# Performance work log

Hardware: AMD Instinct MI355X
Metric: run time of the kernel (lower is better)

## Reference

```python
"""Hybrid bidirectional encoder trunk (DEPTH layers) applied to two request batches with shared weights.

Each layer: pre-RMSNorm -> ONE combined input projection whose columns are partitioned into
[q | k | v | ssm-input | attention-gate | ssm-gate]. Branch A is a bidirectional S5-style MIMO
complex-diagonal state-space layer (32 groups of 16 channels, 64-dim complex state per group,
ZOH discretisation, associative scan forward and backward, sum of the two directions, + D*u, then
GELU and a GLU that projects to D_MODEL). Branch B is bidirectional grouped-query attention (16 q /
4 kv heads, head_dim 64) with per-head RMS-normalised q/k and 2-D axial rotary positions over the
token grid (row = t // GRID_W, col = t % GRID_W), swept in 128-query blocks, then projected to
D_MODEL. Branches are merged by per-channel sigmoid gates computed from the normalised input, then
one output projection adds to the residual. Then pre-RMSNorm squared-ReLU MLP (4*D_MODEL).

Inputs:  x_prompt (BATCH, SEQ, D_MODEL), x_sample (DEC_BATCH, DEC_SEQ, D_MODEL), weights stacked
         with a leading DEPTH axis.
Outputs: (y_prompt (BATCH, SEQ, D_MODEL), y_sample (DEC_BATCH, DEC_SEQ, D_MODEL)).
"""
import math
import jax, jax.numpy as jnp
from jax import lax

D_MODEL = 1024
BATCH = 16
SEQ = 4096
DEPTH = 2
DEC_BATCH = 2
DEC_SEQ = 8192

GRID_W = 64
N_Q_HEADS = 16
N_KV_HEADS = 4
HEAD_DIM = 64
Q_BLOCK = 128
ROPE_THETA = 10000.0
AXIS_DIM = HEAD_DIM // 2
Q_WIDTH = N_Q_HEADS * HEAD_DIM
KV_WIDTH = N_KV_HEADS * HEAD_DIM
SSM_WIDTH = 512
SSM_GROUP = 16
N_SSM_GROUPS = SSM_WIDTH // SSM_GROUP
SSM_STATE = 64
N_DIRECTIONS = 2
STEP_MIN = 1e-3
STEP_MAX = 1e-1
D_FF = 4 * D_MODEL
EPS = 1e-6
IN_WIDTH = Q_WIDTH + 2 * KV_WIDTH + SSM_WIDTH + 2 * D_MODEL
SPLIT_POINTS = (
    Q_WIDTH,
    Q_WIDTH + KV_WIDTH,
    Q_WIDTH + 2 * KV_WIDTH,
    Q_WIDTH + 2 * KV_WIDTH + SSM_WIDTH,
    Q_WIDTH + 2 * KV_WIDTH + SSM_WIDTH + D_MODEL,
)


def rms_norm(x, gain):
    xf = x.astype(jnp.float32)
    xf = xf * lax.rsqrt(jnp.mean(xf * xf, axis=-1, keepdims=True) + EPS)
    return (xf * gain.astype(jnp.float32)).astype(x.dtype)


def axial_rope_tables(seq_len):
    """cos/sin of shape (L, HEAD_DIM//2): first AXIS_DIM//2 pairs use the row index,
    the remaining pairs use the column index."""
    rows = seq_len // GRID_W
    row_idx = jnp.broadcast_to(jnp.arange(rows)[:, None], (rows, GRID_W)).reshape(seq_len)
    col_idx = jnp.broadcast_to(jnp.arange(GRID_W)[None, :], (rows, GRID_W)).reshape(seq_len)
    inv_freq = ROPE_THETA ** (-jnp.arange(0, AXIS_DIM, 2, dtype=jnp.float32) / AXIS_DIM)
    ang_r = row_idx.astype(jnp.float32)[:, None] * inv_freq[None, :]
    ang_c = col_idx.astype(jnp.float32)[:, None] * inv_freq[None, :]
    ang = jnp.concatenate([ang_r, ang_c], axis=-1)
    return jnp.cos(ang), jnp.sin(ang)


def apply_axial_rope(x, cos, sin):
    xf = x.astype(jnp.float32).reshape(*x.shape[:-1], HEAD_DIM // 2, 2)
    x1, x2 = xf[..., 0], xf[..., 1]
    c = cos[:, None, :]
    s = sin[:, None, :]
    out = jnp.stack([x1 * c - x2 * s, x1 * s + x2 * c], axis=-1).reshape(x.shape)
    return out.astype(x.dtype)


def gqa_attention(q, k, v):
    """Bidirectional GQA swept over 128-query blocks.
    q (B, L, Hq, Dh), k/v (B, L, Hkv, Dh) -> (B, L, Hq*Dh)."""
    b, l = q.shape[0], q.shape[1]
    rep = N_Q_HEADS // N_KV_HEADS
    n_blocks = l // Q_BLOCK
    qb = q.reshape(b, n_blocks, Q_BLOCK, N_KV_HEADS, rep, HEAD_DIM).transpose(1, 0, 2, 3, 4, 5)
    scale = HEAD_DIM ** -0.5

    def block(q_blk):
        s = jnp.einsum("bqgrd,bkgd->bgrqk", q_blk, k,
                       preferred_element_type=jnp.float32) * scale
        p = jax.nn.softmax(s, axis=-1)
        return jnp.einsum("bgrqk,bkgd->bqgrd", p.astype(v.dtype), v)

    o = lax.map(block, qb)
    return o.transpose(1, 0, 2, 3, 4, 5).reshape(b, l, Q_WIDTH)


def _linear_recurrence(e1, e2):
    a1, x1 = e1
    a2, x2 = e2
    return a1 * a2, a2 * x1 + x2


def s5_bidirectional(u, lam_re, lam_im, log_step, b_re, b_im, c_re, c_im, d_skip):
    """u (B, L, SSM_WIDTH); direction-stacked params: lam (2, G, P), log_step (2, G),
    b (2, G, P, 16), c (2, G, 16, P); d_skip (SSM_WIDTH,). Returns (B, L, SSM_WIDTH)."""
    bsz, l, _ = u.shape
    uf = u.astype(jnp.float32).reshape(bsz, l, N_SSM_GROUPS, SSM_GROUP)
    lam = lax.complex(lam_re.astype(jnp.float32), lam_im.astype(jnp.float32))
    step = jnp.exp(log_step.astype(jnp.float32))
    lam_bar = jnp.exp(lam * step[..., None])
    b = lax.complex(b_re.astype(jnp.float32), b_im.astype(jnp.float32))
    b_bar = ((lam_bar - 1.0) / lam)[..., None] * b
    c = lax.complex(c_re.astype(jnp.float32), c_im.astype(jnp.float32))

    def one_sequence(useq):
        ucx = useq.astype(jnp.complex64)
        outs = []
        for direction, rev in ((0, False), (1, True)):
            bu = jnp.einsum("gpc,lgc->lgp", b_bar[direction], ucx)
            a = jnp.broadcast_to(lam_bar[direction], bu.shape)
            _, h = lax.associative_scan(_linear_recurrence, (a, bu), reverse=rev, axis=0)
            outs.append(jnp.einsum("gcp,lgp->lgc", c[direction], h).real)
        return outs[0] + outs[1]

    y = lax.map(one_sequence, uf)
    y = y + d_skip.astype(jnp.float32).reshape(N_SSM_GROUPS, SSM_GROUP) * uf
    return y.reshape(bsz, l, SSM_WIDTH).astype(u.dtype)


def encoder_layer(x, cos, sin, norm_mix, w_in, q_norm, k_norm, w_attn_proj,
                  lam_re, lam_im, log_step, b_re, b_im, c_re, c_im, d_skip,
                  w_glu_a, w_glu_b, w_out, norm_mlp, w_ff1, w_ff2):
    bsz, l, _ = x.shape
    xn = rms_norm(x, norm_mix)
    proj = xn @ w_in
    q, k, v, u, g_attn, g_ssm = jnp.split(proj, SPLIT_POINTS, axis=-1)

    q = rms_norm(q.reshape(bsz, l, N_Q_HEADS, HEAD_DIM), q_norm)
    k = rms_norm(k.reshape(bsz, l, N_KV_HEADS, HEAD_DIM), k_norm)
    q = apply_axial_rope(q, cos, sin)
    k = apply_axial_rope(k, cos, sin)
    v = v.reshape(bsz, l, N_KV_HEADS, HEAD_DIM)
    attn_out = gqa_attention(q, k, v) @ w_attn_proj

    y = jax.nn.gelu(s5_bidirectional(u, lam_re, lam_im, log_step, b_re, b_im, c_re, c_im, d_skip))
    ssm_out = (y @ w_glu_a) * jax.nn.sigmoid(y @ w_glu_b)

    merged = jax.nn.sigmoid(g_attn) * attn_out + jax.nn.sigmoid(g_ssm) * ssm_out
    x = x + merged @ w_out

    h = rms_norm(x, norm_mlp)
    x = x + jnp.square(jax.nn.relu(h @ w_ff1)) @ w_ff2
    return x


def setup_inputs(seed: int = 0) -> dict:
    key = jax.random.key(seed)
    ks = jax.random.split(key, 24)
    f32 = jnp.float32

    def normal(k, shape, scale):
        return jax.random.normal(k, shape, f32) * scale

    n_idx = jnp.arange(SSM_STATE, dtype=f32)
    lam_shape = (DEPTH, N_DIRECTIONS, N_SSM_GROUPS, SSM_STATE)
    return {
        "x_prompt": jax.random.normal(ks[0], (BATCH, SEQ, D_MODEL), f32),
        "x_sample": jax.random.normal(ks[1], (DEC_BATCH, DEC_SEQ, D_MODEL), f32),
        "norm_mix": 1.0 + normal(ks[2], (DEPTH, D_MODEL), 0.02),
        "w_in": normal(ks[3], (DEPTH, D_MODEL, IN_WIDTH), D_MODEL ** -0.5),
        "q_norm": 1.0 + normal(ks[4], (DEPTH, HEAD_DIM), 0.02),
        "k_norm": 1.0 + normal(ks[5], (DEPTH, HEAD_DIM), 0.02),
        "w_attn_proj": normal(ks[6], (DEPTH, Q_WIDTH, D_MODEL), Q_WIDTH ** -0.5),
        "ssm_lambda_re": -0.5 + normal(ks[7], lam_shape, 0.01),
        "ssm_lambda_im": math.pi * n_idx + normal(ks[8], lam_shape, 0.01),
        "ssm_log_step": jax.random.uniform(ks[9], (DEPTH, N_DIRECTIONS, N_SSM_GROUPS), f32,
                                           math.log(STEP_MIN), math.log(STEP_MAX)),
        "ssm_b_re": normal(ks[10], (DEPTH, N_DIRECTIONS, N_SSM_GROUPS, SSM_STATE, SSM_GROUP), SSM_GROUP ** -0.5),
        "ssm_b_im": normal(ks[11], (DEPTH, N_DIRECTIONS, N_SSM_GROUPS, SSM_STATE, SSM_GROUP), SSM_GROUP ** -0.5),
        "ssm_c_re": normal(ks[12], (DEPTH, N_DIRECTIONS, N_SSM_GROUPS, SSM_GROUP, SSM_STATE), SSM_STATE ** -0.5),
        "ssm_c_im": normal(ks[13], (DEPTH, N_DIRECTIONS, N_SSM_GROUPS, SSM_GROUP, SSM_STATE), SSM_STATE ** -0.5),
        "ssm_d": normal(ks[14], (DEPTH, SSM_WIDTH), 1.0),
        "w_glu_a": normal(ks[15], (DEPTH, SSM_WIDTH, D_MODEL), SSM_WIDTH ** -0.5),
        "w_glu_b": normal(ks[16], (DEPTH, SSM_WIDTH, D_MODEL), SSM_WIDTH ** -0.5),
        "w_out": normal(ks[17], (DEPTH, D_MODEL, D_MODEL), D_MODEL ** -0.5),
        "norm_mlp": 1.0 + normal(ks[18], (DEPTH, D_MODEL), 0.02),
        "w_ff1": normal(ks[19], (DEPTH, D_MODEL, D_FF), D_MODEL ** -0.5),
        "w_ff2": normal(ks[20], (DEPTH, D_FF, D_MODEL), D_FF ** -0.5),
    }


def reference(x_prompt, x_sample, norm_mix, w_in, q_norm, k_norm, w_attn_proj,
              ssm_lambda_re, ssm_lambda_im, ssm_log_step, ssm_b_re, ssm_b_im,
              ssm_c_re, ssm_c_im, ssm_d, w_glu_a, w_glu_b, w_out, norm_mlp, w_ff1, w_ff2):
    def trunk(x):
        cos, sin = axial_rope_tables(x.shape[1])
        for i in range(DEPTH):
            x = encoder_layer(
                x, cos, sin, norm_mix[i], w_in[i], q_norm[i], k_norm[i], w_attn_proj[i],
                ssm_lambda_re[i], ssm_lambda_im[i], ssm_log_step[i], ssm_b_re[i], ssm_b_im[i],
                ssm_c_re[i], ssm_c_im[i], ssm_d[i], w_glu_a[i], w_glu_b[i], w_out[i],
                norm_mlp[i], w_ff1[i], w_ff2[i])
        return x

    y_prompt = trunk(x_prompt)
    y_sample = trunk(x_sample)
    return (y_prompt, y_sample)
```

## Files before the change

kernel.hip:

```cpp
#include <hip/hip_runtime.h>
#include <hip/hip_cooperative_groups.h>
#include <cstdio>
namespace cg = cooperative_groups;

typedef unsigned short u16;
typedef __attribute__((ext_vector_type(8))) short bf16x8;
typedef __attribute__((ext_vector_type(4))) float f32x4;
typedef __attribute__((ext_vector_type(16))) float f32x16;
typedef __attribute__((ext_vector_type(4))) unsigned u32x4;
typedef __attribute__((ext_vector_type(2))) unsigned u32x2;
typedef __attribute__((ext_vector_type(2))) float f32x2;
typedef __attribute__((ext_vector_type(2))) __bf16 bf16v2;

#define DI __device__ __forceinline__
#ifndef PROBE_MASK
#define PROBE_MASK 0
#endif
#ifndef N_LAUNCH_MODE
#define N_LAUNCH_MODE 1
#endif

constexpr int NT = 81920;
constexpr int NTP = 65536;
constexpr int NCH = 2560;
constexpr int ASTR = 768;
constexpr int NPHASE = 22;
constexpr int LDS_BYTES = 131072;

constexpr size_t MiB = 1ull << 20;
constexpr size_t WS_WT_IN = 0;
constexpr size_t WS_WT_AP = 16 * MiB;
constexpr size_t WS_WT_GA = 20 * MiB;
constexpr size_t WS_WT_GB = 22 * MiB;
constexpr size_t WS_WT_OUT = 24 * MiB;
constexpr size_t WS_WT_FF1 = 28 * MiB;
constexpr size_t WS_WT_FF2 = 44 * MiB;
constexpr size_t WS_W1T = 60 * MiB;
constexpr size_t WS_WYT = 76 * MiB;
constexpr size_t WS_LPOW = 124 * MiB;
constexpr size_t WS_BBAR = 127 * MiB;
constexpr size_t WS_KTAB = 128 * MiB;
constexpr size_t WS_ROPE = 132 * MiB;
constexpr size_t WS_XN = 133 * MiB;
constexpr size_t WS_BIG = 293 * MiB;
constexpr size_t WS_Q = WS_BIG;
constexpr size_t WS_K = WS_BIG + 160 * MiB;
constexpr size_t WS_VT = WS_BIG + 200 * MiB;
constexpr size_t WS_ASSM = WS_BIG + 240 * MiB;
constexpr size_t WS_S = WS_BIG + 360 * MiB;
constexpr size_t WS_Y = WS_BIG + 440 * MiB;
constexpr size_t WS_ATTO = WS_BIG + 520 * MiB;
constexpr size_t WS_FF = WS_BIG;
constexpr size_t WS_END = WS_BIG + 680 * MiB;

struct P {
  const float* in[21];
  float* out;
  unsigned char* ws;
  int ph_lo, ph_hi;
};

DI u16 f2bf(float f) { unsigned u = __float_as_uint(f); u += 0x7fffu + ((u >> 16) & 1u); return (u16)(u >> 16); }
DI float bf2f(u16 h) { return __uint_as_float(((unsigned)h) << 16); }
DI unsigned pk2(float a, float b) {
  f32x2 v; v[0] = a; v[1] = b;
  bf16v2 r = __builtin_convertvector(v, bf16v2);
  return __builtin_bit_cast(unsigned, r);
}
DI float sigmoidf_(float x) { return 1.0f / (1.0f + __expf(-x)); }
DI float gelu_tanh(float x) {
  float z = 0.7978845608028654f * (x + 0.044715f * x * x * x);
  float e = __expf(2.0f * z);
  return 0.5f * x * (2.0f - 2.0f / (e + 1.0f));
}


DI void sincos_d(double x, double* sn, double* cs) {
  const double TWO_PI_HI = 6.283185307179586232e+00, TWO_PI_LO = 2.449293598294706414e-16;
  double k = rint(x * 0.15915494309189534561);
  double r = (x - k * TWO_PI_HI) - k * TWO_PI_LO;
  r *= 0.25;
  double r2 = r * r;
  double s = 1.0, c = 1.0;
  s = 1.0 - r2 / (18.0 * 19.0);
  s = 1.0 - r2 / (16.0 * 17.0) * s;
  s = 1.0 - r2 / (14.0 * 15.0) * s;
  s = 1.0 - r2 / (12.0 * 13.0) * s;
  s = 1.0 - r2 / (10.0 * 11.0) * s;
  s = 1.0 - r2 / (8.0 * 9.0) * s;
  s = 1.0 - r2 / (6.0 * 7.0) * s;
  s = 1.0 - r2 / (4.0 * 5.0) * s;
  s = 1.0 - r2 / (2.0 * 3.0) * s;
  s *= r;
  c = 1.0 - r2 / (17.0 * 18.0);
  c = 1.0 - r2 / (15.0 * 16.0) * c;
  c = 1.0 - r2 / (13.0 * 14.0) * c;
  c = 1.0 - r2 / (11.0 * 12.0) * c;
  c = 1.0 - r2 / (9.0 * 10.0) * c;
  c = 1.0 - r2 / (7.0 * 8.0) * c;
  c = 1.0 - r2 / (5.0 * 6.0) * c;
  c = 1.0 - r2 / (3.0 * 4.0) * c;
  c = 1.0 - r2 / (1.0 * 2.0) * c;
  double s2 = 2.0 * s * c, c2 = c * c - s * s;
  *sn = 2.0 * s2 * c2; *cs = c2 * c2 - s2 * s2;
}

DI int opaque_tid() { int t = threadIdx.x; asm volatile("" : "+v"(t)); return t; }
DI const char* sgpr_ptr(const char* p) { asm("" : "+s"(p)); return p; }
#define WAIT_V(n) asm volatile("s_waitcnt vmcnt(" #n ")" ::: "memory")
#define WAIT_L(n) asm volatile("s_waitcnt lgkmcnt(" #n ")" ::: "memory")
#define BAR __builtin_amdgcn_s_barrier()
#define SCHED __builtin_amdgcn_sched_barrier(0)
#define GLDS(gp, lp) __builtin_amdgcn_global_load_lds((const unsigned*)(gp), (unsigned*)(lp), 16, 0, 0)

constexpr int GBK = 64, GHALF = 128, GHT = GHALF * GBK;
DI int lds_byte(int r, int c) {
  int st = (r >> 4) * 2 + (c >> 5), rr = r & 15, cc = c & 31, ob = rr * 64 + cc * 2;
  return st * 1024 + (ob ^ (((ob >> 9) & 1) << 5));
}
DI void stage_rc(int b, int& R, int& C) {
  int st = b / 1024, sb = b % 1024, swz = sb ^ (((sb >> 9) & 1) << 5);
  R = (st >> 1) * 16 + swz / 64; C = (st & 1) * 32 + (swz % 64) / 2;
}

typedef f32x4 AccT[2][2][4][2];

template <class Epi>
DI void gemm_tile(const u16* __restrict__ A, const u16* __restrict__ Bt, const int lda, const int ldb, const int K, Epi&& epi) {
  const int TID = opaque_tid();
  extern __shared__ __attribute__((aligned(16))) unsigned char smem[];
  u16* shm = (u16*)smem;
#define SA(b, h) (shm + ((b) * 2 + (h)) * GHT)
#define SB(b, h) (shm + (4 + (b) * 2 + (h)) * GHT)
  int R0, C0, R1, C1;
  stage_rc(TID * 16, R0, C0);
  stage_rc(TID * 16 + 8192, R1, C1);
  const unsigned voA0 = (unsigned)(R0 * lda + C0) * 2u, voA1 = (unsigned)(R1 * lda + C1) * 2u;
  const unsigned voB0 = (unsigned)(R0 * ldb + C0) * 2u, voB1 = (unsigned)(R1 * ldb + C1) * 2u;
  const int hA = GHALF * lda, hB = GHALF * ldb;
  const unsigned wid_u = __builtin_amdgcn_readfirstlane(TID >> 6);
#define STAGE_A(PTR, half, kt) do { const char* _g = sgpr_ptr((const char*)(A + (size_t)(half) * hA + (size_t)(kt) * GBK)); \
    char* _l = (char*)(PTR) + wid_u * 1024u; \
    GLDS(_g + voA0, _l); GLDS(_g + voA1, _l + 8192); } while (0)
#define STAGE_B(PTR, half, kt) do { const char* _g = sgpr_ptr((const char*)(Bt + (size_t)(half) * hB + (size_t)(kt) * GBK)); \
    char* _l = (char*)(PTR) + wid_u * 1024u; \
    GLDS(_g + voB0, _l); GLDS(_g + voB1, _l + 8192); } while (0)
#define LDA(dst, b, h) for (int m = 0; m < 4; ++m) for (int k = 0; k < 2; ++k) \
    dst[m][k] = *reinterpret_cast<const bf16x8*>((char*)SA(b, h) + lds_byte(wr * 64 + m * 16 + fr, k * 32 + fq * 8))
#define LDB(dst, b, h) for (int n = 0; n < 2; ++n) for (int k = 0; k < 2; ++k) \
    dst[n][k] = *reinterpret_cast<const bf16x8*>((char*)SB(b, h) + lds_byte(wc * 32 + n * 16 + fr, k * 32 + fq * 8))
#define MMA(ai, bj, At, Bq) do { __builtin_amdgcn_s_setprio(1); \
    for (int m = 0; m < 4; ++m) for (int n = 0; n < 2; ++n) for (int k = 0; k < 2; ++k) \
      acc[ai][bj][m][n] = __builtin_amdgcn_mfma_f32_16x16x32_bf16(At[m][k], Bq[n][k], acc[ai][bj][m][n], 0, 0, 0); \
    __builtin_amdgcn_s_setprio(0); } while (0)

  const int wid = TID >> 6, lane = TID & 63, wr = wid >> 2, wc = wid & 3, fr = lane & 15, fq = lane >> 4;
  AccT acc;
#pragma unroll
  for (int a = 0; a < 2; ++a)
#pragma unroll
    for (int b = 0; b < 2; ++b)
#pragma unroll
      for (int m = 0; m < 4; ++m)
#pragma unroll
        for (int n = 0; n < 2; ++n) acc[a][b][m][n] = f32x4{0.f, 0.f, 0.f, 0.f};
  bf16x8 At[4][2], B0[2][2], B1[2][2];
  const int nt = K / GBK;
  STAGE_B(SB(0, 0), 0, 0); STAGE_A(SA(0, 0), 0, 0);
  STAGE_B(SB(0, 1), 1, 0); STAGE_A(SA(0, 1), 1, 0);
  if (wr == 1) BAR;
  WAIT_V(4); BAR;
  STAGE_B(SB(1, 0), 0, 1); STAGE_A(SA(1, 0), 0, 1); STAGE_B(SB(1, 1), 1, 1);
  WAIT_V(6); BAR;
  for (int t = 0; t < nt - 2; t += 2) {
    LDB(B0, 0, 0); SCHED; LDA(At, 0, 0); STAGE_A(SA(1, 1), 1, t + 1);
    WAIT_L(8); BAR; WAIT_L(0); MMA(0, 0, At, B0); BAR; SCHED;
    LDB(B1, 0, 1); STAGE_B(SB(0, 0), 0, t + 2);
    BAR; WAIT_L(0); MMA(0, 1, At, B1); BAR;
    LDA(At, 0, 1); STAGE_A(SA(0, 0), 0, t + 2);
    BAR; WAIT_L(0); MMA(1, 0, At, B0); BAR; SCHED;
    STAGE_B(SB(0, 1), 1, t + 2);
    WAIT_V(6); BAR; MMA(1, 1, At, B1); BAR;
    LDB(B0, 1, 0); SCHED; LDA(At, 1, 0); STAGE_A(SA(0, 1), 1, t + 2);
    WAIT_L(8); BAR; WAIT_L(0); MMA(0, 0, At, B0); BAR; SCHED;
    LDB(B1, 1, 1); STAGE_B(SB(1, 0), 0, t + 3);
    BAR; WAIT_L(0); MMA(0, 1, At, B1); BAR;
    LDA(At, 1, 1); STAGE_A(SA(1, 0), 0, t + 3);
    BAR; WAIT_L(0); MMA(1, 0, At, B0); BAR; SCHED;
    STAGE_B(SB(1, 1), 1, t + 3);
    WAIT_V(6); BAR; MMA(1, 1, At, B1); BAR;
  }
  { LDB(B0, 0, 0); LDA(At, 0, 0); STAGE_A(SA(1, 1), 1, nt - 1);
    BAR; WAIT_L(0); MMA(0, 0, At, B0); BAR;
    LDB(B1, 0, 1); BAR; WAIT_L(0); MMA(0, 1, At, B1); BAR;
    LDA(At, 0, 1); WAIT_V(4); BAR; WAIT_L(0); MMA(1, 0, At, B0); MMA(1, 1, At, B1); BAR; }
  { LDB(B0, 1, 0); LDA(At, 1, 0); WAIT_V(2); BAR; WAIT_L(0); MMA(0, 0, At, B0); BAR;
    LDB(B1, 1, 1); WAIT_V(0); BAR; WAIT_L(0); MMA(0, 1, At, B1); BAR;
    LDA(At, 1, 1); BAR; WAIT_L(0); MMA(1, 0, At, B0); MMA(1, 1, At, B1); BAR; }
  if (wr == 0) BAR;
  epi(acc);
#undef SA
#undef SB
}

template <class F>
DI void epi_for(AccT& acc, F&& f) {
  const int TID = opaque_tid();
  const int _wid = TID >> 6, _lane = TID & 63, _wr = _wid >> 2, _wc = _wid & 3, _fr = _lane & 15, _fq = _lane >> 4;
#pragma unroll
  for (int _ai = 0; _ai < 2; ++_ai)
#pragma unroll
    for (int _bj = 0; _bj < 2; ++_bj)
#pragma unroll
      for (int _m = 0; _m < 4; ++_m)
#pragma unroll
        for (int _n = 0; _n < 2; ++_n)
          f(_ai * 128 + _wr * 64 + _m * 16 + _fq * 4, _bj * 128 + _wc * 32 + _n * 16 + _fr, acc[_ai][_bj][_m][_n]);
}

DI void tile_map(int w, int ntn, int& tm, int& tn) {
  int xcd = w & 7, r = w >> 3;
  tn = r % ntn; tm = (r / ntn) * 8 + xcd;
}

DI void transpose_tile(const float* __restrict__ src, int N, u16* __restrict__ dst, int K, int tk, int tn) {
  const int TID = opaque_tid();
  extern __shared__ __attribute__((aligned(16))) unsigned char smem[];
  float* tile = (float*)smem;
  const int t = TID;
  {
    int rk = t >> 3, cs = (t & 7) * 8;
    const float4* s = (const float4*)(src + (size_t)(tk * 64 + rk) * N + tn * 64 + cs);
    float4 a = s[0], b = s[1];
    float* d = tile + rk * 65 + cs;
    d[0] = a.x; d[1] = a.y; d[2] = a.z; d[3] = a.w; d[4] = b.x; d[5] = b.y; d[6] = b.z; d[7] = b.w;
  }
  __syncthreads();
  {
    int n = t >> 3, ks = (t & 7) * 8;
    u32x4 o;
    o[0] = pk2(tile[(ks + 0) * 65 + n], tile[(ks + 1) * 65 + n]);
    o[1] = pk2(tile[(ks + 2) * 65 + n], tile[(ks + 3) * 65 + n]);
    o[2] = pk2(tile[(ks + 4) * 65 + n], tile[(ks + 5) * 65 + n]);
    o[3] = pk2(tile[(ks + 6) * 65 + n], tile[(ks + 7) * 65 + n]);
    *(u32x4*)(dst + (size_t)(tn * 64 + n) * K + tk * 64 + ks) = o;
  }
  __syncthreads();
}

DI void phase_prep_a(const P& p) {
  const int TID = opaque_tid();
  const int bid = blockIdx.x, nb = gridDim.x;
  for (int w = bid; w < 7680; w += nb) {
    int layer = w / 3840, r = w % 3840;
    const float* src; u16* dst; int K, N, tl;
    if (r < 1024) { src = p.in[3] + (size_t)layer * 1024 * 4096; dst = (u16*)(p.ws + WS_WT_IN) + (size_t)layer * 4096 * 1024; K = 1024; N = 4096; tl = r; }
    else if (r < 1280) { src = p.in[6] + (size_t)layer * 1024 * 1024; dst = (u16*)(p.ws + WS_WT_AP) + (size_t)layer * 1024 * 1024; K = 1024; N = 1024; tl = r - 1024; }
    else if (r < 1408) { src = p.in[15] + (size_t)layer * 512 * 1024; dst = (u16*)(p.ws + WS_WT_GA) + (size_t)layer * 1024 * 512; K = 512; N = 1024; tl = r - 1280; }
    else if (r < 1536) { src = p.in[16] + (size_t)layer * 512 * 1024; dst = (u16*)(p.ws + WS_WT_GB) + (size_t)layer * 1024 * 512; K = 512; N = 1024; tl = r - 1408; }
    else if (r < 1792) { src = p.in[17] + (size_t)layer * 1024 * 1024; dst = (u16*)(p.ws + WS_WT_OUT) + (size_t)layer * 1024 * 1024; K = 1024; N = 1024; tl = r - 1536; }
    else if (r < 2816) { src = p.in[19] + (size_t)layer * 1024 * 4096; dst = (u16*)(p.ws + WS_WT_FF1) + (size_t)layer * 4096 * 1024; K = 1024; N = 4096; tl = r - 1792; }
    else { src = p.in[20] + (size_t)layer * 4096 * 1024; dst = (u16*)(p.ws + WS_WT_FF2) + (size_t)layer * 1024 * 4096; K = 4096; N = 1024; tl = r - 2816; }
    int ntn = N / 64;
    transpose_tile(src, N, dst, K, tl / ntn, tl % ntn);
  }
  const int gtid = bid * blockDim.x + TID, nth = nb * blockDim.x;
  float2* LP = (float2*)(p.ws + WS_LPOW);
  float2* BB = (float2*)(p.ws + WS_BBAR);
  for (int i = gtid; i < 8192; i += nth) {
    int lg = i >> 6;
    double step = exp((double)p.in[9][lg]);
    double lr = p.in[7][i], li = p.in[8][i];
    double zr = lr * step, zi = li * step;
    for (int tau = 0; tau <= 32; ++tau) {
      double e = exp(zr * tau), sn, cs;
      sincos_d(zi * tau, &sn, &cs);
      LP[(size_t)i * 33 + tau] = make_float2((float)(e * cs), (float)(e * sn));
    }
    double e = exp(zr), sn, cs;
    sincos_d(zi, &sn, &cs);
    double nr = e * cs - 1.0, ni = e * sn, den = lr * lr + li * li;
    double fr = (nr * lr + ni * li) / den, fi = (ni * lr - nr * li) / den;
    for (int ci = 0; ci < 16; ++ci) {
      double br = p.in[10][(size_t)i * 16 + ci], bi = p.in[11][(size_t)i * 16 + ci];
      BB[(size_t)i * 16 + ci] = make_float2((float)(fr * br - fi * bi), (float)(fr * bi + fi * br));
    }
  }
  float2* RP = (float2*)(p.ws + WS_ROPE);
  for (int i = gtid; i < 128 * 16; i += nth) {
    int pos = i >> 4, f = i & 15;
    double inv = exp(-(double)(2 * f) / 32.0 * 9.210340371976184);
    double sn, cs;
    sincos_d((double)pos * inv, &sn, &cs);
    RP[i] = make_float2((float)cs, (float)sn);
  }
}

DI void phase_prep_b(const P& p) {
  const int TID = opaque_tid();
  const int gtid = blockIdx.x * blockDim.x + TID, nth = gridDim.x * blockDim.x;
  const float2* LP = (const float2*)(p.ws + WS_LPOW);
  const float2* BB = (const float2*)(p.ws + WS_BBAR);
  float* KT = (float*)(p.ws + WS_KTAB);
  const float* cre = p.in[12];
  const float* cim = p.in[13];
  for (int i = gtid; i < (1 << 20); i += nth) {
    int ci = i & 15, co = (i >> 4) & 15, tau = (i >> 8) & 31, lg = i >> 13;
    float s = 0.f;
    for (int pp = 0; pp < 64; ++pp) {
      float cr = cre[(size_t)(lg * 16 + co) * 64 + pp], cI = cim[(size_t)(lg * 16 + co) * 64 + pp];
      float2 l = LP[(size_t)(lg * 64 + pp) * 33 + tau];
      float2 b = BB[(size_t)(lg * 64 + pp) * 16 + ci];
      float xr = l.x * b.x - l.y * b.y, xi = l.x * b.y + l.y * b.x;
      s += cr * xr - cI * xi;
    }
    KT[i] = s;
  }
  u16* W1 = (u16*)(p.ws + WS_W1T);
  for (int i = gtid; i < (1 << 23); i += nth) {
    int k = i & 511, n = (i >> 9) & 255, g = (i >> 17) & 31, layer = i >> 22;
    int dir = n >> 7, pp = (n >> 1) & 63, ri = n & 1, s = k >> 4, ci = k & 15;
    int e = dir ? s : 31 - s;
    int lg = (layer * 2 + dir) * 32 + g;
    float2 l = LP[(size_t)(lg * 64 + pp) * 33 + e];
    float2 b = BB[(size_t)(lg * 64 + pp) * 16 + ci];
    float v = ri ? (l.x * b.y + l.y * b.x) : (l.x * b.x - l.y * b.y);
    W1[i] = f2bf(v);
  }
  u16* WY = (u16*)(p.ws + WS_WYT);
  for (int i = gtid; i < (1 << 23); i += nth) {
    int kk = i & 255, n = (i >> 8) & 511, g = (i >> 17) & 31, layer = i >> 22;
    int t = n >> 4, co = n & 15, dir = kk >> 7, pp = (kk >> 1) & 63, ri = kk & 1;
    int e = dir ? 32 - t : t + 1;
    int lg = (layer * 2 + dir) * 32 + g;
    float cr = cre[(size_t)(lg * 16 + co) * 64 + pp], cI = cim[(size_t)(lg * 16 + co) * 64 + pp];
    float2 l = LP[(size_t)(lg * 64 + pp) * 33 + e];
    float v = ri ? -(cr * l.y + cI * l.x) : (cr * l.x - cI * l.y);
    WY[((size_t)((layer * 32 + g) * 512 + n)) * ASTR + 512 + kk] = f2bf(v);
  }
}

DI void phase_prep_c(const P& p) {
  const int TID = opaque_tid();
  const int gtid = blockIdx.x * blockDim.x + TID, nth = gridDim.x * blockDim.x;
  const float* KT = (const float*)(p.ws + WS_KTAB);
  u16* WY = (u16*)(p.ws + WS_WYT);
  for (int i = gtid; i < (1 << 21); i += nth) {
    int k8 = i & 63, n = (i >> 6) & 511, g = (i >> 15) & 31, layer = i >> 20;
    int t = n >> 4, co = n & 15, s = k8 >> 1, ci0 = (k8 & 1) * 8;
    int tau = t - s;
    float v[8];
    if (tau > 0) {
      const float* q = KT + ((((size_t)(layer * 2 + 0) * 32 + g) * 32 + tau) * 16 + co) * 16 + ci0;
#pragma unroll
      for (int j = 0; j < 8; ++j) v[j] = q[j];
    } else if (tau < 0) {
      const float* q = KT + ((((size_t)(layer * 2 + 1) * 32 + g) * 32 - tau) * 16 + co) * 16 + ci0;
#pragma unroll
      for (int j = 0; j < 8; ++j) v[j] = q[j];
    } else {
      const float* q0 = KT + ((((size_t)(layer * 2 + 0) * 32 + g) * 32) * 16 + co) * 16 + ci0;
      const float* q1 = KT + ((((size_t)(layer * 2 + 1) * 32 + g) * 32) * 16 + co) * 16 + ci0;
#pragma unroll
      for (int j = 0; j < 8; ++j) v[j] = q0[j] + q1[j];
    }
    u32x4 o;
    o[0] = pk2(v[0], v[1]); o[1] = pk2(v[2], v[3]); o[2] = pk2(v[4], v[5]); o[3] = pk2(v[6], v[7]);
    *(u32x4*)(WY + ((size_t)((layer * 32 + g) * 512 + n)) * ASTR + k8 * 8) = o;
  }
}

DI const float* xrow(const P& p, int layer, int tok) {
  if (layer == 0) return tok < NTP ? p.in[0] + (size_t)tok * 1024 : p.in[1] + (size_t)(tok - NTP) * 1024;
  return p.out + (size_t)tok * 1024;
}
DI void phase_norm(const P& p, const float* __restrict__ src0, const float* __restrict__ src1, const float* __restrict__ gain) {
  const int TID = opaque_tid();
  const int lane = TID & 63, wave = TID >> 6;
  u16* XN = (u16*)(p.ws + WS_XN);
  float4 g4[4];
#pragma unroll
  for (int i = 0; i < 4; ++i) g4[i] = *(const float4*)(gain + i * 256 + lane * 4);
  for (int tok = blockIdx.x * 8 + wave; tok < NT; tok += gridDim.x * 8) {
    const float* x = tok < NTP ? src0 + (size_t)tok * 1024 : src1 + (size_t)(tok - NTP) * 1024;
    float4 v[4];
    float ss = 0.f;
#pragma unroll
    for (int i = 0; i < 4; ++i) {
      v[i] = *(const float4*)(x + i * 256 + lane * 4);
      ss += v[i].x * v[i].x + v[i].y * v[i].y + v[i].z * v[i].z + v[i].w * v[i].w;
    }
#pragma unroll
    for (int o = 32; o >= 1; o >>= 1) ss += __shfl_xor(ss, o);
    float rstd = rsqrtf(ss * (1.0f / 1024.0f) + 1e-6f);
#pragma unroll
    for (int i = 0; i < 4; ++i) {
      u32x2 o;
      o[0] = pk2(v[i].x * rstd * g4[i].x, v[i].y * rstd * g4[i].y);
      o[1] = pk2(v[i].z * rstd * g4[i].z, v[i].w * rstd * g4[i].w);
      *(u32x2*)(XN + (size_t)tok * 1024 + i * 256 + lane * 4) = o;
    }
  }
}

DI void phase_scan(const P& p, int layer) {
  const int TID = opaque_tid();
  const int gtid = blockIdx.x * blockDim.x + TID, nth = gridDim.x * blockDim.x;
  const float2* LP = (const float2*)(p.ws + WS_LPOW);
  for (int i = gtid; i < 18 * 4096; i += nth) {
    int pp = i & 63, dir = (i >> 6) & 1, g = (i >> 7) & 31, seq = i >> 12;
    int c0 = seq < 16 ? seq * 128 : 2048 + (seq - 16) * 256;
    int nc = seq < 16 ? 128 : 256;
    float2 a = LP[(size_t)(((layer * 2 + dir) * 32 + g) * 64 + pp) * 33 + 32];
    const float2* S = (const float2*)(p.ws + WS_S) + ((size_t)(g * NCH + c0) * 256 + dir * 128 + pp * 2) / 2;
    unsigned* H = (unsigned*)((u16*)(p.ws + WS_ASSM) + (size_t)(g * NCH + c0) * ASTR + 512 + dir * 128 + pp * 2);
    float hr = 0.f, hi = 0.f;
    if (dir == 0) {
#pragma unroll 8
      for (int c = 0; c < nc; ++c) {
        H[(size_t)c * (ASTR / 2)] = pk2(hr, hi);
        float2 s = S[(size_t)c * 128];
        float nr = a.x * hr - a.y * hi + s.x;
        hi = a.x * hi + a.y * hr + s.y;
        hr = nr;
      }
    } else {
#pragma unroll 8
      for (int c = nc - 1; c >= 0; --c) {
        H[(size_t)c * (ASTR / 2)] = pk2(hr, hi);
        float2 s = S[(size_t)c * 128];
        float nr = a.x * hr - a.y * hi + s.x;
        hi = a.x * hi + a.y * hr + s.y;
        hr = nr;
      }
    }
  }
}

#define MFMA32(a, b, c) __builtin_amdgcn_mfma_f32_32x32x16_bf16((a), (b), (c), 0, 0, 0)
DI void attn_item(const P& p, int seq_start, int L, int head, int qb) {
  const int TID = opaque_tid();
  extern __shared__ __attribute__((aligned(16))) unsigned char smem[];
  const u16* Q = (const u16*)(p.ws + WS_Q);
  const u16* KB = (const u16*)(p.ws + WS_K);
  const u16* VT = (const u16*)(p.ws + WS_VT);
  u16* O = (u16*)(p.ws + WS_ATTO);
  const int tid = TID, wave = tid >> 6, lane = tid & 63, r = lane & 31, h = lane >> 5;
  const int kvh = head >> 2;
  const int q0 = seq_start + qb * 512 + wave * 64;
  bf16x8 qf[2][4];
#pragma unroll
  for (int nt = 0; nt < 2; ++nt)
#pragma unroll
    for (int ds = 0; ds < 4; ++ds)
      qf[nt][ds] = *(const bf16x8*)(Q + (size_t)(q0 + nt * 32 + r) * 1024 + head * 64 + ds * 16 + h * 8);
#pragma unroll
  for (int nt = 0; nt < 2; ++nt)
#pragma unroll
    for (int ds = 0; ds < 4; ++ds) asm volatile("" ::"v"(qf[nt][ds]));
  const int srow = tid >> 3, spos = tid & 7, scc = spos ^ ((srow >> 1) & 7);
  const u16* kg = KB + ((size_t)kvh * NT + seq_start + srow) * 64 + scc * 8;
  const u16* vg = VT + (size_t)(kvh * 64 + srow) * NT + seq_start + scc * 8;
  unsigned char* ldst = smem + tid * 16;
  const int nkt = L >> 6;
  const int pr = ((r >> 4) * 16) + (((r >> 2) & 1) * 8) + (((r >> 3) & 1) * 4) + (r & 3);
  int koff[4];
#pragma unroll
  for (int ds = 0; ds < 4; ++ds) koff[ds] = pr * 128 + (((ds * 2 + h) ^ ((pr >> 1) & 7)) << 4);
  const int vxh = ((r >> 1) & 7) >> 1;
  const int vbase = 8192 + r * 128 + ((h ^ ((r >> 1) & 1)) << 4);

  f32x16 o[2][2];
#pragma unroll
  for (int a = 0; a < 2; ++a)
#pragma unroll
    for (int b = 0; b < 2; ++b)
#pragma unroll
      for (int j = 0; j < 16; ++j) o[a][b][j] = 0.f;
  float mrun[2] = {0.f, 0.f}, lrun[2] = {0.f, 0.f};

  GLDS(kg, ldst); GLDS(vg, ldst + 8192);
  GLDS(kg + 64 * 64, ldst + 16384); GLDS(vg + 64, ldst + 16384 + 8192);
  int bcur = 0;
  for (int t = 0; t < nkt; ++t) {
    if (t + 1 < nkt) { WAIT_V(2); } else { WAIT_V(0); }
    BAR;
    if (t + 2 < nkt) {
      int bn = bcur + 2; if (bn >= 3) bn -= 3;
      GLDS(kg + (size_t)(t + 2) * 64 * 64, ldst + bn * 16384);
      GLDS(vg + (t + 2) * 64, ldst + bn * 16384 + 8192);
    }
    const unsigned char* kb = smem + bcur * 16384;
#pragma unroll 1
    for (int kt = 0; kt < 2; ++kt) {
      bf16x8 kf[4], vf[2][2];
#pragma unroll
      for (int ds = 0; ds < 4; ++ds) kf[ds] = *(const bf16x8*)(kb + koff[ds] + kt * 4096);
#pragma unroll
      for (int s2 = 0; s2 < 2; ++s2)
#pragma unroll
        for (int mt = 0; mt < 2; ++mt) vf[s2][mt] = *(const bf16x8*)(kb + vbase + (((kt * 2 + s2) ^ vxh) << 5) + mt * 4096);
      f32x16 sc[2];
#pragma unroll
      for (int nt = 0; nt < 2; ++nt)
#pragma unroll
        for (int j = 0; j < 16; ++j) sc[nt][j] = -mrun[nt];
#pragma unroll
      for (int ds = 0; ds < 4; ++ds)
#pragma unroll
        for (int nt = 0; nt < 2; ++nt) sc[nt] = MFMA32(kf[ds], qf[nt][ds], sc[nt]);
      float mx[2];
#pragma unroll
      for (int nt = 0; nt < 2; ++nt) {
        float m0 = sc[nt][0];
#pragma unroll
        for (int j = 1; j < 16; ++j) m0 = fmaxf(m0, sc[nt][j]);
        mx[nt] = m0;
      }
      if (__any((fabsf(mx[0]) > 16.0f) | (fabsf(mx[1]) > 16.0f))) {
#pragma unroll
        for (int nt = 0; nt < 2; ++nt) {
          const float mp = fmaxf(mx[nt], __shfl_xor(mx[nt], 32));
          const float dm = (fabsf(mp) > 12.0f) ? mp : 0.0f;
          const float alpha = __builtin_amdgcn_exp2f(-dm);
          mrun[nt] += dm;
          lrun[nt] *= alpha;
#pragma unroll
          for (int j = 0; j < 16; ++j) sc[nt][j] -= dm;
#pragma unroll
          for (int mt = 0; mt < 2; ++mt)
#pragma unroll
            for (int j = 0; j < 16; ++j) o[mt][nt][j] *= alpha;
        }
      }
#pragma unroll
      for (int nt = 0; nt < 2; ++nt) {
        float sum = 0.f;
#pragma unroll
        for (int j = 0; j < 16; ++j) { float pv = __builtin_amdgcn_exp2f(sc[nt][j]); sc[nt][j] = pv; sum += pv; }
        lrun[nt] += sum;
      }
#pragma unroll
      for (int s2 = 0; s2 < 2; ++s2) {
        bf16x8 pf[2];
#pragma unroll
        for (int nt = 0; nt < 2; ++nt) {
          u32x4 pk;
#pragma unroll
          for (int i = 0; i < 4; ++i) pk[i] = pk2(sc[nt][s2 * 8 + 2 * i], sc[nt][s2 * 8 + 2 * i + 1]);
          pf[nt] = __builtin_bit_cast(bf16x8, pk);
        }
#pragma unroll
        for (int mt = 0; mt < 2; ++mt)
#pragma unroll
          for (int nt = 0; nt < 2; ++nt) o[mt][nt] = MFMA32(vf[s2][mt], pf[nt], o[mt][nt]);
      }
    }
    bcur = bcur + 1; if (bcur >= 3) bcur = 0;
  }
#pragma unroll
  for (int nt = 0; nt < 2; ++nt) {
    float l = lrun[nt] + __shfl_xor(lrun[nt], 32);
    float inv = 1.0f / l;
    const int tok = q0 + nt * 32 + r;
#pragma unroll
    for (int mt = 0; mt < 2; ++mt)
#pragma unroll
      for (int jg = 0; jg < 4; ++jg) {
        u32x2 ov;
        ov[0] = pk2(o[mt][nt][jg * 4 + 0] * inv, o[mt][nt][jg * 4 + 1] * inv);
        ov[1] = pk2(o[mt][nt][jg * 4 + 2] * inv, o[mt][nt][jg * 4 + 3] * inv);
        *(u32x2*)(O + (size_t)tok * 1024 + head * 64 + mt * 32 + jg * 8 + h * 4) = ov;
      }
  }
  WAIT_L(0);
  BAR;
}


enum { EK_P1 = 0, EK_S, EK_Y, EK_M0, EK_M1, EK_M2, EK_M3, EK_M4, EK_OUT, EK_FF1, EK_FF2 };
struct Job {
  const u16* A; const u16* Bt;
  int lda, ldb, K, kind, tm, tn, layer;
};

DI void epi_p1(const P& p, const Job& jb, AccT& acc) {
  const int TID = opaque_tid();
  const int ft = jb.tm, tt = jb.tn, layer = jb.layer;
  u16* Q = (u16*)(p.ws + WS_Q);
  u16* KB = (u16*)(p.ws + WS_K);
  u16* VT = (u16*)(p.ws + WS_VT);
  u16* AS = (u16*)(p.ws + WS_ASSM);
  const float* qn = p.in[4] + layer * 64;
  const float* kn = p.in[5] + layer * 64;
  const float2* RP = (const float2*)(p.ws + WS_ROPE);
  const int wid = TID >> 6, lane = TID & 63, wr = wid >> 2, wc = wid & 3, fr = lane & 15, fq = lane >> 4;
#pragma unroll
  for (int ai = 0; ai < 2; ++ai) {
    const int fb = ft * 256 + ai * 128 + wr * 64;
#pragma unroll
    for (int bj = 0; bj < 2; ++bj)
#pragma unroll
      for (int n = 0; n < 2; ++n) {
        const int tok = tt * 256 + bj * 128 + wc * 32 + n * 16 + fr;
        if (ft < 5) {
          float ss = 0.f;
#pragma unroll
          for (int m = 0; m < 4; ++m)
#pragma unroll
            for (int j = 0; j < 4; ++j) { float a = acc[ai][bj][m][n][j]; ss += a * a; }
          ss += __shfl_xor(ss, 16);
          ss += __shfl_xor(ss, 32);
          float rstd = rsqrtf(ss * (1.0f / 64.0f) + 1e-6f);
          const float* gn = (ft < 4) ? qn : kn;
          if (ft < 4) rstd *= 0.125f * 1.4426950408889634f;
          const int pos = tok < NTP ? (tok & 4095) : ((tok - NTP) & 8191);
          const int prow = pos >> 6, pcol = pos & 63;
#pragma unroll
          for (int m = 0; m < 4; ++m) {
            const int d0 = m * 16 + fq * 4;
            const float4 g4 = *(const float4*)(gn + d0);
            float v0 = acc[ai][bj][m][n][0] * rstd * g4.x, v1 = acc[ai][bj][m][n][1] * rstd * g4.y;
            float v2 = acc[ai][bj][m][n][2] * rstd * g4.z, v3 = acc[ai][bj][m][n][3] * rstd * g4.w;
            const int i0 = (m & 1) * 8 + fq * 2;
            const float2* rp = RP + ((m < 2) ? prow : pcol) * 16 + i0;
            float2 cs0 = rp[0], cs1 = rp[1];
            u32x2 o;
            o[0] = pk2(v0 * cs0.x - v1 * cs0.y, v0 * cs0.y + v1 * cs0.x);
            o[1] = pk2(v2 * cs1.x - v3 * cs1.y, v2 * cs1.y + v3 * cs1.x);
            if (ft < 4) *(u32x2*)(Q + (size_t)tok * 1024 + fb + d0) = o;
            else *(u32x2*)(KB + ((size_t)((fb - 1024) >> 6) * NT + tok) * 64 + d0) = o;
          }
        } else if (ft == 5) {
          const int kvh = (fb - 1280) >> 6;
#pragma unroll
          for (int m = 0; m < 4; ++m)
#pragma unroll
            for (int j = 0; j < 4; ++j)
              VT[(size_t)(kvh * 64 + m * 16 + fq * 4 + j) * NT + tok] = f2bf(acc[ai][bj][m][n][j]);
        } else {
#pragma unroll
          for (int m = 0; m < 4; ++m) {
            const int g = ((fb - 1536) >> 4) + m;
            u32x2 o;
            o[0] = pk2(acc[ai][bj][m][n][0], acc[ai][bj][m][n][1]);
            o[1] = pk2(acc[ai][bj][m][n][2], acc[ai][bj][m][n][3]);
            *(u32x2*)(AS + ((size_t)g * NCH + (tok >> 5)) * ASTR + (tok & 31) * 16 + fq * 4) = o;
          }
        }
      }
  }
}

DI u32x2 ld8(const u16* q) { return *(const u32x2*)q; }
DI float bflo(unsigned u) { return __uint_as_float(u << 16); }
DI float bfhi(unsigned u) { return __uint_as_float(u & 0xffff0000u); }

DI void run_epilogue(const P& p, const Job& jb, AccT& acc) {
  const int tm = jb.tm, tn = jb.tn, layer = jb.layer;
  switch (jb.kind) {
    case EK_P1: epi_p1(p, jb, acc); break;
    case EK_S: {
      float* Sg = (float*)(p.ws + WS_S) + (size_t)tn * 256 * 256;
      epi_for(acc, [&](const int row0, const int col, const f32x4 v) {
        *(f32x4*)(Sg + (size_t)col * 256 + row0) = v;
      });
    } break;
    case EK_Y: {
      const int g = tn / 10;
      const u16* Ug = jb.Bt;
      u16* Y = (u16*)(p.ws + WS_Y);
      const float* dsk = p.in[14] + layer * 512 + g * 16;
      const int ch0 = (tn % 10) * 256;
      epi_for(acc, [&](const int row0, const int col, const f32x4 v) {
        const int r = tm * 256 + row0;
        const int t = r >> 4, co = r & 15;
        const f32x4 dv = *(const f32x4*)(dsk + co);
        const u32x2 u = ld8(Ug + (size_t)col * ASTR + r);
        u32x2 o;
        o[0] = pk2(gelu_tanh(v[0] + dv[0] * bflo(u[0])), gelu_tanh(v[1] + dv[1] * bfhi(u[0])));
        o[1] = pk2(gelu_tanh(v[2] + dv[2] * bflo(u[1])), gelu_tanh(v[3] + dv[3] * bfhi(u[1])));
        *(u32x2*)(Y + ((size_t)(ch0 + col) * 32 + t) * 512 + g * 16 + co) = o;
      });
    } break;
    case EK_M0: case EK_M1: case EK_M2: case EK_M3: case EK_M4: {
      u16* t1 = (u16*)(p.ws + WS_Q) + (size_t)tn * 256 * 1024 + tm * 256;
      u16* t2 = (u16*)(p.ws + WS_ASSM) + (size_t)tn * 256 * 1024 + tm * 256;
      const int kind = jb.kind;
      epi_for(acc, [&](const int row0, const int col, const f32x4 v) {
        const size_t o = (size_t)col * 1024 + row0;
        f32x4 r;
        if (kind == EK_M0 || kind == EK_M3) {
#pragma unroll
          for (int j = 0; j < 4; ++j) r[j] = sigmoidf_(v[j]);
        } else {
          const u32x2 a = ld8(t1 + o);
          const float a0 = bflo(a[0]), a1 = bfhi(a[0]), a2 = bflo(a[1]), a3 = bfhi(a[1]);
          if (kind == EK_M1) { r[0] = v[0] * a0; r[1] = v[1] * a1; r[2] = v[2] * a2; r[3] = v[3] * a3; }
          else if (kind == EK_M2) { r[0] = sigmoidf_(v[0]) * a0; r[1] = sigmoidf_(v[1]) * a1; r[2] = sigmoidf_(v[2]) * a2; r[3] = sigmoidf_(v[3]) * a3; }
          else {
            const u32x2 b = ld8(t2 + o);
            r[0] = bflo(b[0]) * v[0] + a0; r[1] = bfhi(b[0]) * v[1] + a1; r[2] = bflo(b[1]) * v[2] + a2; r[3] = bfhi(b[1]) * v[3] + a3;
          }
        }
        u32x2 w; w[0] = pk2(r[0], r[1]); w[1] = pk2(r[2], r[3]);
        if (kind == EK_M3) *(u32x2*)(t2 + o) = w; else *(u32x2*)(t1 + o) = w;
      });
    } break;
    case EK_OUT: {
      epi_for(acc, [&](const int row0, const int col, const f32x4 v) {
        const int tok = tn * 256 + col, c = tm * 256 + row0;
        const f32x4 x = *(const f32x4*)(xrow(p, layer, tok) + c);
        *(f32x4*)(p.out + (size_t)tok * 1024 + c) = x + v;
      });
    } break;
    case EK_FF1: {
      u16* f = (u16*)(p.ws + WS_FF) + (size_t)tn * 256 * 4096 + tm * 256;
      epi_for(acc, [&](const int row0, const int col, const f32x4 v) {
        const float a0 = fmaxf(v[0], 0.f), a1 = fmaxf(v[1], 0.f), a2 = fmaxf(v[2], 0.f), a3 = fmaxf(v[3], 0.f);
        u32x2 w; w[0] = pk2(a0 * a0, a1 * a1); w[1] = pk2(a2 * a2, a3 * a3);
        *(u32x2*)(f + (size_t)col * 4096 + row0) = w;
      });
    } break;
    case EK_FF2: {
      float* o = p.out + (size_t)tn * 256 * 1024 + tm * 256;
      epi_for(acc, [&](const int row0, const int col, const f32x4 v) {
        f32x4* q = (f32x4*)(o + (size_t)col * 1024 + row0);
        *q = *q + v;
      });
    } break;
  }
}

DI void make_job(const P& p, int layer, int s, int w, int step, Job& jb) {
  const u16* XN = (const u16*)(p.ws + WS_XN);
  jb.layer = layer;
  if (s == 1) {
    int g = w / 10;
    jb.A = (const u16*)(p.ws + WS_W1T) + ((size_t)layer * 32 + g) * 256 * 512;
    jb.Bt = (const u16*)(p.ws + WS_ASSM) + (size_t)w * 256 * ASTR;
    jb.lda = 512; jb.ldb = ASTR; jb.K = 512; jb.kind = EK_S; jb.tm = 0; jb.tn = w;
    return;
  }
  if (s == 3) {
    int gc = w >> 1, rt = w & 1, g = gc / 10;
    jb.A = (const u16*)(p.ws + WS_WYT) + (((size_t)layer * 32 + g) * 512 + rt * 256) * ASTR;
    jb.Bt = (const u16*)(p.ws + WS_ASSM) + (size_t)gc * 256 * ASTR;
    jb.lda = ASTR; jb.ldb = ASTR; jb.K = ASTR; jb.kind = EK_Y; jb.tm = rt; jb.tn = gc;
    return;
  }
  const int nft = (s == 0) ? 8 : (s == 7) ? 16 : 4;
  int tt, ft; tile_map(w, nft, tt, ft);
  jb.tm = ft; jb.tn = tt;
  jb.lda = 1024; jb.ldb = 1024; jb.K = 1024;
  if (s == 0) {
    jb.A = (const u16*)(p.ws + WS_WT_IN) + (size_t)layer * 4096 * 1024 + (size_t)ft * 256 * 1024;
    jb.Bt = XN + (size_t)tt * 256 * 1024; jb.kind = EK_P1;
  } else if (s == 4) {
    jb.kind = EK_M0 + step;
    if (step < 2) {
      jb.A = (const u16*)(p.ws + (step == 0 ? WS_WT_GB : WS_WT_GA)) + (size_t)layer * 1024 * 512 + (size_t)ft * 256 * 512;
      jb.Bt = (const u16*)(p.ws + WS_Y) + (size_t)tt * 256 * 512;
      jb.lda = 512; jb.ldb = 512; jb.K = 512;
    } else if (step < 4) {
      jb.A = (const u16*)(p.ws + WS_WT_IN) + (size_t)layer * 4096 * 1024 + (size_t)((step == 2 ? 3072 : 2048) + ft * 256) * 1024;
      jb.Bt = XN + (size_t)tt * 256 * 1024;
    } else {
      jb.A = (const u16*)(p.ws + WS_WT_AP) + (size_t)layer * 1024 * 1024 + (size_t)ft * 256 * 1024;
      jb.Bt = (const u16*)(p.ws + WS_ATTO) + (size_t)tt * 256 * 1024;
    }
  } else if (s == 5) {
    jb.A = (const u16*)(p.ws + WS_WT_OUT) + (size_t)layer * 1024 * 1024 + (size_t)ft * 256 * 1024;
    jb.Bt = (const u16*)(p.ws + WS_Q) + (size_t)tt * 256 * 1024; jb.kind = EK_OUT;
  } else if (s == 7) {
    jb.A = (const u16*)(p.ws + WS_WT_FF1) + (size_t)layer * 4096 * 1024 + (size_t)ft * 256 * 1024;
    jb.Bt = XN + (size_t)tt * 256 * 1024; jb.kind = EK_FF1;
  } else {
    jb.A = (const u16*)(p.ws + WS_WT_FF2) + (size_t)layer * 1024 * 4096 + (size_t)ft * 256 * 4096;
    jb.Bt = (const u16*)(p.ws + WS_FF) + (size_t)tt * 256 * 4096;
    jb.lda = 4096; jb.ldb = 4096; jb.K = 4096; jb.kind = EK_FF2;
  }
}

DI void phase_jobs(const P& p, int layer, int s) {
  int nitems, nsteps = 1, nattn = 0;
  switch (s) {
    case 0: nitems = 2560; break;
    case 1: nitems = 320; break;
    case 3: nitems = 3200; nattn = 2560; break;
    case 4: nitems = 1280; nsteps = 5; break;
    case 5: nitems = 1280; break;
    case 7: nitems = 5120; break;
    default: nitems = 1280; break;
  }
  for (int w = blockIdx.x; w < nitems; w += gridDim.x) {
    if (w < nattn) {
      int seq_start, L, head, qb;
      if (w < 512) {
        int xcd = w & 7, r = w >> 3;
        int seq = xcd >> 2, kvh = xcd & 3;
        seq_start = NTP + seq * 8192; L = 8192; head = kvh * 4 + (r >> 4); qb = r & 15;
      } else {
        int w2 = w - 512, xcd = w2 & 7, r = w2 >> 3;
        int grp = (r >> 5) * 8 + xcd, within = r & 31;
        int seq = grp >> 2, kvh = grp & 3;
        seq_start = seq * 4096; L = 4096; head = kvh * 4 + (within >> 3); qb = within & 7;
      }
      attn_item(p, seq_start, L, head, qb);
    } else {
      for (int step = 0; step < nsteps; ++step) {
        Job jb;
        make_job(p, layer, s, w - nattn, step, jb);
        gemm_tile(jb.A, jb.Bt, jb.lda, jb.ldb, jb.K, [&](AccT& acc) { run_epilogue(p, jb, acc); });
      }
    }
  }
}

DI void run_phase(const P& p, int ph) {
  if (ph == 0) { phase_prep_a(p); return; }
  if (ph == 1) { phase_prep_b(p); return; }
  if (ph == 2) { phase_prep_c(p); phase_norm(p, p.in[0], p.in[1], p.in[2]); return; }
  int layer = (ph - 3) / 10, s = (ph - 3) % 10;
  if (s == 2) phase_scan(p, layer);
  else if (s == 6) phase_norm(p, p.out, p.out + (size_t)NTP * 1024, p.in[18] + layer * 1024);
  else if (s == 9) phase_norm(p, p.out, p.out + (size_t)NTP * 1024, p.in[2] + (layer + 1) * 1024);
  else phase_jobs(p, layer, s);
}

__global__ void __launch_bounds__(512, 2) mega_coop(P p) {
  cg::grid_group grid = cg::this_grid();
  for (int ph = p.ph_lo; ph < p.ph_hi; ++ph) {
    run_phase(p, ph);
#if PROBE_MASK
    {
      const int s_ = ph < 3 ? -1 : (ph - 3) % 10;
      bool rep = false;
      if ((PROBE_MASK & 1) && s_ == 3) rep = true;
      if ((PROBE_MASK & 2) && (s_ == 0 || s_ == 4 || s_ == 7)) rep = true;
      if ((PROBE_MASK & 4) && (ph < 3 || s_ == 1 || s_ == 2 || s_ == 6 || s_ == 9)) rep = true;
      if (rep) run_phase(p, ph);
    }
#endif
    if (ph + 1 < p.ph_hi) grid.sync();
  }
}
#if N_LAUNCH_MODE == 0
__global__ void __launch_bounds__(512, 2) mega_one(P p) {
  run_phase(p, p.ph_lo);
}
#endif

extern "C" void kernel_launch(void* const* d_in, const int* in_sizes, int n_in, void* d_out, int out_size, void* d_ws, size_t ws_size,
                              hipStream_t stream) {
  static int grid = 0;
  if (grid == 0) {
    if (n_in != 21 || ws_size < WS_END) { fprintf(stderr, "kernel_launch: unexpected n_in %d / ws_size %zu (need %zu)\n", n_in, ws_size, (size_t)WS_END); grid = -1; return; }
    int dev = 0, cus = 0, per_cu = 0;
    hipGetDevice(&dev);
    hipDeviceGetAttribute(&cus, hipDeviceAttributeMultiprocessorCount, dev);
    hipFuncSetAttribute((const void*)mega_coop, hipFuncAttributeMaxDynamicSharedMemorySize, LDS_BYTES);
#if N_LAUNCH_MODE == 0
    hipFuncSetAttribute((const void*)mega_one, hipFuncAttributeMaxDynamicSharedMemorySize, LDS_BYTES);
#endif
    hipOccupancyMaxActiveBlocksPerMultiprocessor(&per_cu, (const void*)mega_coop, 512, LDS_BYTES);
    if (per_cu < 1) { fprintf(stderr, "kernel_launch: occupancy query says %d blocks/CU\n", per_cu); per_cu = 1; }
    (void)hipGetLastError();
    grid = cus * 1;
  }
  if (grid < 0) return;
  P p{};
  for (int i = 0; i < 21; ++i) p.in[i] = (const float*)d_in[i];
  p.out = (float*)d_out;
  p.ws = (unsigned char*)d_ws;
#if N_LAUNCH_MODE == 1
  p.ph_lo = 0; p.ph_hi = NPHASE;
  void* args[] = {&p};
  hipError_t e = hipLaunchCooperativeKernel((const void*)mega_coop, dim3(grid), dim3(512), args, LDS_BYTES, stream);
  if (e != hipSuccess) fprintf(stderr, "cooperative launch failed: %s (grid %d)\n", hipGetErrorString(e), grid);
#else
  for (int ph = 0; ph < NPHASE; ++ph) {
    p.ph_lo = ph; p.ph_hi = ph + 1;
    hipLaunchKernelGGL(mega_one, dim3(grid), dim3(512), LDS_BYTES, stream, p);
  }
#endif
}
```

Baseline: 11.59 ms.

## Fold RMSNorm gains into weights and defer row scaling to GEMM epilogues

Removes the two standalone RMSNorm phases per layer, which cuts the phase count and grid syncs from 22 to 19. The norm gains are folded into the transposed W_in and W_ff1 weights during prep. Per-token sum-of-squares are written by the residual-add epilogues and applied as a row scale in the consuming GEMM epilogues. Epilogues are restructured to stage the accumulators through swizzled LDS and write 8-wide vectorized outputs, with Q/K/V/U split into separate epilogue kinds and V computed with swapped operands. It also changes the FF and Y buffer layouts to blocked tiles and adds probe and stagger-sleep knobs; in exchange, the un-normalized activations are stored in bf16 before scaling, which may change precision.

```diff
diff --git a/kernel.hip b/kernel.hip
--- a/kernel.hip
+++ b/kernel.hip
@@ -16,6 +16,9 @@
 #ifndef PROBE_MASK
 #define PROBE_MASK 0
 #endif
+#ifndef STAGGER_SLEEP
+#define STAGGER_SLEEP 0
+#endif
 #ifndef N_LAUNCH_MODE
 #define N_LAUNCH_MODE 1
 #endif
@@ -24,8 +27,8 @@
 constexpr int NTP = 65536;
 constexpr int NCH = 2560;
 constexpr int ASTR = 768;
-constexpr int NPHASE = 22;
-constexpr int LDS_BYTES = 131072;
+constexpr int NPHASE = 19;
+constexpr int LDS_BYTES = 131072 + 1024;
 
 constexpr size_t MiB = 1ull << 20;
 constexpr size_t WS_WT_IN = 0;
@@ -41,8 +44,9 @@
 constexpr size_t WS_BBAR = 127 * MiB;
 constexpr size_t WS_KTAB = 128 * MiB;
 constexpr size_t WS_ROPE = 132 * MiB;
-constexpr size_t WS_XN = 133 * MiB;
-constexpr size_t WS_BIG = 293 * MiB;
+constexpr size_t WS_SSQ = 133 * MiB;
+constexpr size_t WS_XN = 135 * MiB;
+constexpr size_t WS_BIG = 295 * MiB;
 constexpr size_t WS_Q = WS_BIG;
 constexpr size_t WS_K = WS_BIG + 160 * MiB;
 constexpr size_t WS_VT = WS_BIG + 200 * MiB;
@@ -126,7 +130,7 @@
 typedef f32x4 AccT[2][2][4][2];
 
 template <class Epi>
-DI void gemm_tile(const u16* __restrict__ A, const u16* __restrict__ Bt, const int lda, const int ldb, const int K, Epi&& epi) {
+DI void gemm_tile(const u16* __restrict__ A, const u16* __restrict__ Bt, const int lda, const int ldb, const int gsB, const int tmB, const int K, Epi&& epi) {
   const int TID = opaque_tid();
   extern __shared__ __attribute__((aligned(16))) unsigned char smem[];
   u16* shm = (u16*)smem;
@@ -136,13 +140,13 @@
   stage_rc(TID * 16, R0, C0);
   stage_rc(TID * 16 + 8192, R1, C1);
   const unsigned voA0 = (unsigned)(R0 * lda + C0) * 2u, voA1 = (unsigned)(R1 * lda + C1) * 2u;
-  const unsigned voB0 = (unsigned)(R0 * ldb + C0) * 2u, voB1 = (unsigned)(R1 * ldb + C1) * 2u;
+  const unsigned voB0 = (unsigned)(R0 * ldb + (C0 & 15) + (C0 >> 4) * gsB) * 2u, voB1 = (unsigned)(R1 * ldb + (C1 & 15) + (C1 >> 4) * gsB) * 2u;
   const int hA = GHALF * lda, hB = GHALF * ldb;
   const unsigned wid_u = __builtin_amdgcn_readfirstlane(TID >> 6);
 #define STAGE_A(PTR, half, kt) do { const char* _g = sgpr_ptr((const char*)(A + (size_t)(half) * hA + (size_t)(kt) * GBK)); \
     char* _l = (char*)(PTR) + wid_u * 1024u; \
     GLDS(_g + voA0, _l); GLDS(_g + voA1, _l + 8192); } while (0)
-#define STAGE_B(PTR, half, kt) do { const char* _g = sgpr_ptr((const char*)(Bt + (size_t)(half) * hB + (size_t)(kt) * GBK)); \
+#define STAGE_B(PTR, half, kt) do { const char* _g = sgpr_ptr((const char*)(Bt + (size_t)(half) * hB + (tmB ? (size_t)((((kt) >> 2) << 16) + (((kt) & 3) << 6)) : (size_t)(kt) * (size_t)(4 * gsB)))); \
     char* _l = (char*)(PTR) + wid_u * 1024u; \
     GLDS(_g + voB0, _l); GLDS(_g + voB1, _l + 8192); } while (0)
 #define LDA(dst, b, h) for (int m = 0; m < 4; ++m) for (int k = 0; k < 2; ++k) \
@@ -223,7 +227,7 @@
   tn = r % ntn; tm = (r / ntn) * 8 + xcd;
 }
 
-DI void transpose_tile(const float* __restrict__ src, int N, u16* __restrict__ dst, int K, int tk, int tn) {
+DI void transpose_tile(const float* __restrict__ src, int N, u16* __restrict__ dst, int K, int tk, int tn, const float* __restrict__ gain) {
   const int TID = opaque_tid();
   extern __shared__ __attribute__((aligned(16))) unsigned char smem[];
   float* tile = (float*)smem;
@@ -232,6 +236,7 @@
     int rk = t >> 3, cs = (t & 7) * 8;
     const float4* s = (const float4*)(src + (size_t)(tk * 64 + rk) * N + tn * 64 + cs);
     float4 a = s[0], b = s[1];
+    if (gain) { const float gk = gain[tk * 64 + rk]; a.x *= gk; a.y *= gk; a.z *= gk; a.w *= gk; b.x *= gk; b.y *= gk; b.z *= gk; b.w *= gk; }
     float* d = tile + rk * 65 + cs;
     d[0] = a.x; d[1] = a.y; d[2] = a.z; d[3] = a.w; d[4] = b.x; d[5] = b.y; d[6] = b.z; d[7] = b.w;
   }
@@ -253,18 +258,18 @@
   const int bid = blockIdx.x, nb = gridDim.x;
   for (int w = bid; w < 7680; w += nb) {
     int layer = w / 3840, r = w % 3840;
-    const float* src; u16* dst; int K, N, tl;
-    if (r < 1024) { src = p.in[3] + (size_t)layer * 1024 * 4096; dst = (u16*)(p.ws + WS_WT_IN) + (size_t)layer * 4096 * 1024; K = 1024; N = 4096; tl = r; }
+    const float* src; u16* dst; int K, N, tl; const float* gain = nullptr;
+    if (r < 1024) { src = p.in[3] + (size_t)layer * 1024 * 4096; dst = (u16*)(p.ws + WS_WT_IN) + (size_t)layer * 4096 * 1024; K = 1024; N = 4096; tl = r; gain = p.in[2] + layer * 1024; }
     else if (r < 1280) { src = p.in[6] + (size_t)layer * 1024 * 1024; dst = (u16*)(p.ws + WS_WT_AP) + (size_t)layer * 1024 * 1024; K = 1024; N = 1024; tl = r - 1024; }
     else if (r < 1408) { src = p.in[15] + (size_t)layer * 512 * 1024; dst = (u16*)(p.ws + WS_WT_GA) + (size_t)layer * 1024 * 512; K = 512; N = 1024; tl = r - 1280; }
     else if (r < 1536) { src = p.in[16] + (size_t)layer * 512 * 1024; dst = (u16*)(p.ws + WS_WT_GB) + (size_t)layer * 1024 * 512; K = 512; N = 1024; tl = r - 1408; }
     else if (r < 1792) { src = p.in[17] + (size_t)layer * 1024 * 1024; dst = (u16*)(p.ws + WS_WT_OUT) + (size_t)layer * 1024 * 1024; K = 1024; N = 1024; tl = r - 1536; }
-    else if (r < 2816) { src = p.in[19] + (size_t)layer * 1024 * 4096; dst = (u16*)(p.ws + WS_WT_FF1) + (size_t)layer * 4096 * 1024; K = 1024; N = 4096; tl = r - 1792; }
+    else if (r < 2816) { src = p.in[19] + (size_t)layer * 1024 * 4096; dst = (u16*)(p.ws + WS_WT_FF1) + (size_t)layer * 4096 * 1024; K = 1024; N = 4096; tl = r - 1792; gain = p.in[18] + layer * 1024; }
     else { src = p.in[20] + (size_t)layer * 4096 * 1024; dst = (u16*)(p.ws + WS_WT_FF2) + (size_t)layer * 1024 * 4096; K = 4096; N = 1024; tl = r - 2816; }
     int ntn = N / 64;
-    transpose_tile(src, N, dst, K, tl / ntn, tl % ntn);
-  }
-  const int gtid = bid * blockDim.x + TID, nth = nb * blockDim.x;
+    transpose_tile(src, N, dst, K, tl / ntn, tl % ntn, gain);
+  }
+  const int gtid = bid * 512 + TID, nth = nb * 512;
   float2* LP = (float2*)(p.ws + WS_LPOW);
   float2* BB = (float2*)(p.ws + WS_BBAR);
   for (int i = gtid; i < 8192; i += nth) {
@@ -298,7 +303,7 @@
 
 DI void phase_prep_b(const P& p) {
   const int TID = opaque_tid();
-  const int gtid = blockIdx.x * blockDim.x + TID, nth = gridDim.x * blockDim.x;
+  const int gtid = blockIdx.x * 512 + TID, nth = gridDim.x * 512;
   const float2* LP = (const float2*)(p.ws + WS_LPOW);
   const float2* BB = (const float2*)(p.ws + WS_BBAR);
   float* KT = (float*)(p.ws + WS_KTAB);
@@ -342,7 +347,14 @@
 
 DI void phase_prep_c(const P& p) {
   const int TID = opaque_tid();
-  const int gtid = blockIdx.x * blockDim.x + TID, nth = gridDim.x * blockDim.x;
+#if PROBE_MASK & 64
+  {
+    u32x4* dst = (u32x4*)(p.ws + WS_FF);
+    u32x4 z; z[0] = 1; z[1] = 2; z[2] = 3; z[3] = 4;
+    for (unsigned i = blockIdx.x * 512 + TID; i < 640u * 65536u; i += gridDim.x * 512) { z[0] = i * 2654435761u; z[1] = z[0] ^ (i << 7); z[2] = z[1] * 40503u + i; z[3] = z[2] ^ z[0]; dst[i] = z; }
+  }
+#endif
+  const int gtid = blockIdx.x * 512 + TID, nth = gridDim.x * 512;
   const float* KT = (const float*)(p.ws + WS_KTAB);
   u16* WY = (u16*)(p.ws + WS_WYT);
   for (int i = gtid; i < (1 << 21); i += nth) {
@@ -374,13 +386,11 @@
   if (layer == 0) return tok < NTP ? p.in[0] + (size_t)tok * 1024 : p.in[1] + (size_t)(tok - NTP) * 1024;
   return p.out + (size_t)tok * 1024;
 }
-DI void phase_norm(const P& p, const float* __restrict__ src0, const float* __restrict__ src1, const float* __restrict__ gain) {
+DI void phase_convert(const P& p, const float* __restrict__ src0, const float* __restrict__ src1) {
   const int TID = opaque_tid();
   const int lane = TID & 63, wave = TID >> 6;
   u16* XN = (u16*)(p.ws + WS_XN);
-  float4 g4[4];
-#pragma unroll
-  for (int i = 0; i < 4; ++i) g4[i] = *(const float4*)(gain + i * 256 + lane * 4);
+  float* SSQ = (float*)(p.ws + WS_SSQ);
   for (int tok = blockIdx.x * 8 + wave; tok < NT; tok += gridDim.x * 8) {
     const float* x = tok < NTP ? src0 + (size_t)tok * 1024 : src1 + (size_t)(tok - NTP) * 1024;
     float4 v[4];
@@ -392,12 +402,12 @@
     }
 #pragma unroll
     for (int o = 32; o >= 1; o >>= 1) ss += __shfl_xor(ss, o);
-    float rstd = rsqrtf(ss * (1.0f / 1024.0f) + 1e-6f);
+    if (lane < 4) SSQ[(size_t)lane * NT + tok] = lane == 0 ? ss : 0.f;
 #pragma unroll
     for (int i = 0; i < 4; ++i) {
       u32x2 o;
-      o[0] = pk2(v[i].x * rstd * g4[i].x, v[i].y * rstd * g4[i].y);
-      o[1] = pk2(v[i].z * rstd * g4[i].z, v[i].w * rstd * g4[i].w);
+      o[0] = pk2(v[i].x, v[i].y);
+      o[1] = pk2(v[i].z, v[i].w);
       *(u32x2*)(XN + (size_t)tok * 1024 + i * 256 + lane * 4) = o;
     }
   }
@@ -405,7 +415,7 @@
 
 DI void phase_scan(const P& p, int layer) {
   const int TID = opaque_tid();
-  const int gtid = blockIdx.x * blockDim.x + TID, nth = gridDim.x * blockDim.x;
+  const int gtid = blockIdx.x * 512 + TID, nth = gridDim.x * 512;
   const float2* LP = (const float2*)(p.ws + WS_LPOW);
   for (int i = gtid; i < 18 * 4096; i += nth) {
     int pp = i & 63, dir = (i >> 6) & 1, g = (i >> 7) & 31, seq = i >> 12;
@@ -438,8 +448,11 @@
 }
 
 #define MFMA32(a, b, c) __builtin_amdgcn_mfma_f32_32x32x16_bf16((a), (b), (c), 0, 0, 0)
-DI void attn_item(const P& p, int seq_start, int L, int head, int qb) {
+DI void attn_item(const P& pin, int seq_start, int L, int head, int qb) {
   const int TID = opaque_tid();
+  struct { unsigned char* ws; } p;
+  p.ws = pin.ws;
+  asm volatile("" : "+s"(p.ws));
   extern __shared__ __attribute__((aligned(16))) unsigned char smem[];
   const u16* Q = (const u16*)(p.ws + WS_Q);
   const u16* KB = (const u16*)(p.ws + WS_K);
@@ -578,163 +591,221 @@
 }
 
 
-enum { EK_P1 = 0, EK_S, EK_Y, EK_M0, EK_M1, EK_M2, EK_M3, EK_M4, EK_OUT, EK_FF1, EK_FF2 };
+enum { EK_Q = 0, EK_K, EK_V, EK_U, EK_S, EK_Y, EK_M0, EK_M1, EK_M2, EK_M3, EK_M4, EK_OUT, EK_FF1, EK_FF2 };
 struct Job {
   const u16* A; const u16* Bt;
-  int lda, ldb, K, kind, tm, tn, layer;
+  int lda, ldb, gsB, tmB, K, kind, tm, tn, layer;
 };
 
-DI void epi_p1(const P& p, const Job& jb, AccT& acc) {
+DI void stage_acc(AccT& acc, unsigned char* smem, const int tid, const int linear = 0) {
+  const int wid = tid >> 6, lane = tid & 63, wr = wid >> 2, wc = wid & 3, fr = lane & 15, fq = lane >> 4;
+#if PROBE_MASK
+  if (linear) {
+    int k = 0;
+#pragma unroll
+    for (int ai = 0; ai < 2; ++ai)
+#pragma unroll
+      for (int bj = 0; bj < 2; ++bj)
+#pragma unroll
+        for (int m = 0; m < 4; ++m)
+#pragma unroll
+          for (int n = 0; n < 2; ++n) {
+            u32x2 w;
+            w[0] = pk2(acc[ai][bj][m][n][0], acc[ai][bj][m][n][1]);
+            w[1] = pk2(acc[ai][bj][m][n][2], acc[ai][bj][m][n][3]);
+            *(u32x2*)(smem + tid * 8 + k * 4096) = w;
+            ++k;
+          }
+    return;
+  }
+#endif
+#pragma unroll
+  for (int ai = 0; ai < 2; ++ai)
+#pragma unroll
+    for (int bj = 0; bj < 2; ++bj)
+#pragma unroll
+      for (int m = 0; m < 4; ++m)
+#pragma unroll
+        for (int n = 0; n < 2; ++n) {
+          const int col = bj * 128 + wc * 32 + n * 16 + fr;
+          const int row0 = ai * 128 + wr * 64 + m * 16 + fq * 4;
+          u32x2 w;
+          w[0] = pk2(acc[ai][bj][m][n][0], acc[ai][bj][m][n][1]);
+          w[1] = pk2(acc[ai][bj][m][n][2], acc[ai][bj][m][n][3]);
+          *(u32x2*)(smem + col * 512 + (((row0 >> 3) ^ (col & 31)) << 4) + ((row0 & 4) << 1)) = w;
+        }
+}
+DI void unpack8(const u32x4 u, float* f) {
+#pragma unroll
+  for (int i = 0; i < 4; ++i) { f[2 * i] = __uint_as_float(u[i] << 16); f[2 * i + 1] = __uint_as_float(u[i] & 0xffff0000u); }
+}
+DI u32x4 pack8(const float* f) {
+  u32x4 o;
+#pragma unroll
+  for (int i = 0; i < 4; ++i) o[i] = pk2(f[2 * i], f[2 * i + 1]);
+  return o;
+}
+
+DI float tok_rstd(const unsigned char* ws, int tok) {
+  const float* q = (const float*)(ws + WS_SSQ) + tok;
+  return rsqrtf((q[0] + q[NT] + q[2 * NT] + q[3 * (size_t)NT]) * (1.0f / 1024.0f) + 1e-6f);
+}
+DI void run_epilogue(const P& pin, const Job& jb, AccT& acc) {
+  extern __shared__ __attribute__((aligned(16))) unsigned char smem[];
   const int TID = opaque_tid();
-  const int ft = jb.tm, tt = jb.tn, layer = jb.layer;
-  u16* Q = (u16*)(p.ws + WS_Q);
-  u16* KB = (u16*)(p.ws + WS_K);
-  u16* VT = (u16*)(p.ws + WS_VT);
-  u16* AS = (u16*)(p.ws + WS_ASSM);
-  const float* qn = p.in[4] + layer * 64;
-  const float* kn = p.in[5] + layer * 64;
-  const float2* RP = (const float2*)(p.ws + WS_ROPE);
-  const int wid = TID >> 6, lane = TID & 63, wr = wid >> 2, wc = wid & 3, fr = lane & 15, fq = lane >> 4;
-#pragma unroll
-  for (int ai = 0; ai < 2; ++ai) {
-    const int fb = ft * 256 + ai * 128 + wr * 64;
-#pragma unroll
-    for (int bj = 0; bj < 2; ++bj)
-#pragma unroll
-      for (int n = 0; n < 2; ++n) {
-        const int tok = tt * 256 + bj * 128 + wc * 32 + n * 16 + fr;
-        if (ft < 5) {
-          float ss = 0.f;
-#pragma unroll
-          for (int m = 0; m < 4; ++m)
-#pragma unroll
-            for (int j = 0; j < 4; ++j) { float a = acc[ai][bj][m][n][j]; ss += a * a; }
-          ss += __shfl_xor(ss, 16);
-          ss += __shfl_xor(ss, 32);
-          float rstd = rsqrtf(ss * (1.0f / 64.0f) + 1e-6f);
-          const float* gn = (ft < 4) ? qn : kn;
-          if (ft < 4) rstd *= 0.125f * 1.4426950408889634f;
-          const int pos = tok < NTP ? (tok & 4095) : ((tok - NTP) & 8191);
-          const int prow = pos >> 6, pcol = pos & 63;
-#pragma unroll
-          for (int m = 0; m < 4; ++m) {
-            const int d0 = m * 16 + fq * 4;
-            const float4 g4 = *(const float4*)(gn + d0);
-            float v0 = acc[ai][bj][m][n][0] * rstd * g4.x, v1 = acc[ai][bj][m][n][1] * rstd * g4.y;
-            float v2 = acc[ai][bj][m][n][2] * rstd * g4.z, v3 = acc[ai][bj][m][n][3] * rstd * g4.w;
-            const int i0 = (m & 1) * 8 + fq * 2;
-            const float2* rp = RP + ((m < 2) ? prow : pcol) * 16 + i0;
-            float2 cs0 = rp[0], cs1 = rp[1];
-            u32x2 o;
-            o[0] = pk2(v0 * cs0.x - v1 * cs0.y, v0 * cs0.y + v1 * cs0.x);
-            o[1] = pk2(v2 * cs1.x - v3 * cs1.y, v2 * cs1.y + v3 * cs1.x);
-            if (ft < 4) *(u32x2*)(Q + (size_t)tok * 1024 + fb + d0) = o;
-            else *(u32x2*)(KB + ((size_t)((fb - 1024) >> 6) * NT + tok) * 64 + d0) = o;
-          }
-        } else if (ft == 5) {
-          const int kvh = (fb - 1280) >> 6;
-#pragma unroll
-          for (int m = 0; m < 4; ++m)
-#pragma unroll
-            for (int j = 0; j < 4; ++j)
-              VT[(size_t)(kvh * 64 + m * 16 + fq * 4 + j) * NT + tok] = f2bf(acc[ai][bj][m][n][j]);
+  P p = pin;
+  asm volatile("" : "+s"(p.ws), "+s"(p.out));
+  const int tm = jb.tm, tn = jb.tn, layer = jb.layer & 255, kind = jb.kind;
+  const int nit = (jb.layer & 256) ? 8 : (jb.layer & 512) ? 1 : (jb.layer & 1024) ? 0 : 16;
+#if PROBE_MASK
+  if (kind == -1) return;
+  if (kind == -3) {
+    u32x4 z; z[0] = acc[0][0][0][0][0] > 1e30f ? 1u : 0u; z[1] = 2; z[2] = 3; z[3] = 4;
+    for (int it = 0; it < 16; ++it) {
+      const int q = it * 512 + TID;
+      *(u32x4*)((u16*)(p.ws + WS_FF) + (size_t)(tn * 256 + (q >> 5)) * 4096 + tm * 256 + (q & 31) * 8) = z;
+    }
+    return;
+  }
+#endif
+  if (kind == EK_S) {
+    float* Sg = (float*)(p.ws + WS_S) + (size_t)tn * 256 * 256;
+    epi_for(acc, [&](const int row0, const int col, const f32x4 v) { *(f32x4*)(Sg + (size_t)col * 256 + row0) = v; });
+    return;
+  }
+#if PROBE_MASK
+  if (jb.layer & 16384) { if (acc[1][1][3][1][3] == 12345.678f) smem[TID] = 1; }
+  if (!(jb.layer & 2048))
+  for (int rep = (jb.layer & 8192) ? 4 : 1; rep > 0; --rep)
+#endif
+  stage_acc(acc, smem, TID, (jb.layer & 4096) ? 1 : 0);
+  float* lrs = (float*)(smem + 131072);
+  if ((kind <= EK_U || kind == EK_M2 || kind == EK_M3 || kind == EK_FF1) && TID < 256) lrs[TID] = tok_rstd(p.ws, tn * 256 + TID);
+  __syncthreads();
+#pragma unroll 2
+  for (int it = 0; it < nit; ++it) {
+    const int q = it * 512 + TID;
+    int col = q >> 5, c = q & 31;
+    if (kind == EK_U) { col = (q >> 1) & 255; c = ((q >> 9) << 1) | (q & 1); }
+    const u32x4 sv = *(const u32x4*)(smem + col * 512 + ((c ^ (col & 31)) << 4));
+    float f[8], r[8];
+    unpack8(sv, f);
+#if PROBE_MASK
+    if (kind == -2) { if (f[0] > 1e30f) *(u32x4*)(p.ws + WS_FF) = sv; continue; }
+#endif
+    switch (kind) {
+      case EK_Q: case EK_K: {
+        const int tok = tn * 256 + col, hl = c >> 3, d0 = (c & 7) * 8;
+        const float tr = lrs[col];
+        float ss = 0.f;
+#pragma unroll
+        for (int i = 0; i < 8; ++i) { f[i] *= tr; ss += f[i] * f[i]; }
+        ss += __shfl_xor(ss, 1); ss += __shfl_xor(ss, 2); ss += __shfl_xor(ss, 4);
+        float rstd = rsqrtf(ss * (1.0f / 64.0f) + 1e-6f);
+        if (kind == EK_Q) rstd *= 0.125f * 1.4426950408889634f;
+        const float* gn = (kind == EK_Q ? p.in[4] : p.in[5]) + layer * 64 + d0;
+        const f32x4 g0 = *(const f32x4*)gn, g1 = *(const f32x4*)(gn + 4);
+        const int pos = tok < NTP ? (tok & 4095) : ((tok - NTP) & 8191);
+        const int i0 = (c & 7) * 4;
+        const float* rp = (const float*)(p.ws + WS_ROPE) + 2 * ((i0 < 16) ? (pos >> 6) * 16 + i0 : (pos & 63) * 16 + i0 - 16);
+        const f32x4 cs0 = *(const f32x4*)rp, cs1 = *(const f32x4*)(rp + 4);
+        const float x0 = f[0] * rstd * g0[0], x1 = f[1] * rstd * g0[1], x2 = f[2] * rstd * g0[2], x3 = f[3] * rstd * g0[3];
+        const float x4 = f[4] * rstd * g1[0], x5 = f[5] * rstd * g1[1], x6 = f[6] * rstd * g1[2], x7 = f[7] * rstd * g1[3];
+        r[0] = x0 * cs0[0] - x1 * cs0[1]; r[1] = x0 * cs0[1] + x1 * cs0[0];
+        r[2] = x2 * cs0[2] - x3 * cs0[3]; r[3] = x2 * cs0[3] + x3 * cs0[2];
+        r[4] = x4 * cs1[0] - x5 * cs1[1]; r[5] = x4 * cs1[1] + x5 * cs1[0];
+        r[6] = x6 * cs1[2] - x7 * cs1[3]; r[7] = x6 * cs1[3] + x7 * cs1[2];
+        u16* dst = (kind == EK_Q) ? (u16*)(p.ws + WS_Q) + (size_t)tok * 1024 + (tm * 4 + hl) * 64 + d0
+                                  : (u16*)(p.ws + WS_K) + ((size_t)hl * NT + tok) * 64 + d0;
+        *(u32x4*)dst = pack8(r);
+      } break;
+      case EK_V: {
+        {
+          const int tok0 = tn * 256 + c * 8;
+#pragma unroll
+          for (int i = 0; i < 8; ++i) r[i] = f[i] * lrs[c * 8 + i];
+          *(u32x4*)((u16*)(p.ws + WS_VT) + (size_t)col * NT + tok0) = pack8(r);
+        }
+      } break;
+      case EK_U: {
+        const int tok = tn * 256 + col, g = (tm - 6) * 16 + (c >> 1);
+        const float tr = lrs[col];
+#pragma unroll
+        for (int i = 0; i < 8; ++i) r[i] = f[i] * tr;
+        *(u32x4*)((u16*)(p.ws + WS_ASSM) + ((size_t)g * NCH + (tok >> 5)) * ASTR + (tok & 31) * 16 + (c & 1) * 8) = pack8(r);
+      } break;
+      case EK_Y: {
+        const int g = tn / 10, ch = (tn % 10) * 256 + col, r0 = tm * 256 + c * 8;
+        const u32x4 uu = *(const u32x4*)((const u16*)(p.ws + WS_ASSM) + ((size_t)g * NCH + ch) * ASTR + r0);
+        float u[8];
+        unpack8(uu, u);
+        const float* dsk = p.in[14] + layer * 512 + g * 16 + (c & 1) * 8;
+        const f32x4 d0 = *(const f32x4*)dsk, d1 = *(const f32x4*)(dsk + 4);
+#pragma unroll
+        for (int i = 0; i < 4; ++i) { r[i] = gelu_tanh(f[i] + d0[i] * u[i]); r[4 + i] = gelu_tanh(f[4 + i] + d1[i] * u[4 + i]); }
+        *(u32x4*)((u16*)(p.ws + WS_Y) + (size_t)g * NT * 16 + (size_t)ch * 512 + r0) = pack8(r);
+      } break;
+      case EK_M0: case EK_M1: case EK_M2: case EK_M3: case EK_M4: {
+        const size_t o = (size_t)(tn * 256 + col) * 1024 + tm * 256 + c * 8;
+        u16* t1 = (u16*)(p.ws + WS_Q) + o;
+        u16* t2 = (u16*)(p.ws + WS_ASSM) + o;
+        if (kind == EK_M2 || kind == EK_M3) {
+          const float tr = lrs[col];
+#pragma unroll
+          for (int i = 0; i < 8; ++i) f[i] *= tr;
+        }
+        if (kind == EK_M0 || kind == EK_M3) {
+#pragma unroll
+          for (int i = 0; i < 8; ++i) r[i] = sigmoidf_(f[i]);
         } else {
-#pragma unroll
-          for (int m = 0; m < 4; ++m) {
-            const int g = ((fb - 1536) >> 4) + m;
-            u32x2 o;
-            o[0] = pk2(acc[ai][bj][m][n][0], acc[ai][bj][m][n][1]);
-            o[1] = pk2(acc[ai][bj][m][n][2], acc[ai][bj][m][n][3]);
-            *(u32x2*)(AS + ((size_t)g * NCH + (tok >> 5)) * ASTR + (tok & 31) * 16 + fq * 4) = o;
+          float a[8];
+          unpack8(*(const u32x4*)t1, a);
+          if (kind == EK_M1) {
+#pragma unroll
+            for (int i = 0; i < 8; ++i) r[i] = f[i] * a[i];
+          } else if (kind == EK_M2) {
+#pragma unroll
+            for (int i = 0; i < 8; ++i) r[i] = sigmoidf_(f[i]) * a[i];
+          } else {
+            float b[8];
+            unpack8(*(const u32x4*)t2, b);
+#pragma unroll
+            for (int i = 0; i < 8; ++i) r[i] = b[i] * f[i] + a[i];
           }
         }
-      }
-  }
-}
-
-DI u32x2 ld8(const u16* q) { return *(const u32x2*)q; }
-DI float bflo(unsigned u) { return __uint_as_float(u << 16); }
-DI float bfhi(unsigned u) { return __uint_as_float(u & 0xffff0000u); }
-
-DI void run_epilogue(const P& p, const Job& jb, AccT& acc) {
-  const int tm = jb.tm, tn = jb.tn, layer = jb.layer;
-  switch (jb.kind) {
-    case EK_P1: epi_p1(p, jb, acc); break;
-    case EK_S: {
-      float* Sg = (float*)(p.ws + WS_S) + (size_t)tn * 256 * 256;
-      epi_for(acc, [&](const int row0, const int col, const f32x4 v) {
-        *(f32x4*)(Sg + (size_t)col * 256 + row0) = v;
-      });
-    } break;
-    case EK_Y: {
-      const int g = tn / 10;
-      const u16* Ug = jb.Bt;
-      u16* Y = (u16*)(p.ws + WS_Y);
-      const float* dsk = p.in[14] + layer * 512 + g * 16;
-      const int ch0 = (tn % 10) * 256;
-      epi_for(acc, [&](const int row0, const int col, const f32x4 v) {
-        const int r = tm * 256 + row0;
-        const int t = r >> 4, co = r & 15;
-        const f32x4 dv = *(const f32x4*)(dsk + co);
-        const u32x2 u = ld8(Ug + (size_t)col * ASTR + r);
-        u32x2 o;
-        o[0] = pk2(gelu_tanh(v[0] + dv[0] * bflo(u[0])), gelu_tanh(v[1] + dv[1] * bfhi(u[0])));
-        o[1] = pk2(gelu_tanh(v[2] + dv[2] * bflo(u[1])), gelu_tanh(v[3] + dv[3] * bfhi(u[1])));
-        *(u32x2*)(Y + ((size_t)(ch0 + col) * 32 + t) * 512 + g * 16 + co) = o;
-      });
-    } break;
-    case EK_M0: case EK_M1: case EK_M2: case EK_M3: case EK_M4: {
-      u16* t1 = (u16*)(p.ws + WS_Q) + (size_t)tn * 256 * 1024 + tm * 256;
-      u16* t2 = (u16*)(p.ws + WS_ASSM) + (size_t)tn * 256 * 1024 + tm * 256;
-      const int kind = jb.kind;
-      epi_for(acc, [&](const int row0, const int col, const f32x4 v) {
-        const size_t o = (size_t)col * 1024 + row0;
-        f32x4 r;
-        if (kind == EK_M0 || kind == EK_M3) {
-#pragma unroll
-          for (int j = 0; j < 4; ++j) r[j] = sigmoidf_(v[j]);
-        } else {
-          const u32x2 a = ld8(t1 + o);
-          const float a0 = bflo(a[0]), a1 = bfhi(a[0]), a2 = bflo(a[1]), a3 = bfhi(a[1]);
-          if (kind == EK_M1) { r[0] = v[0] * a0; r[1] = v[1] * a1; r[2] = v[2] * a2; r[3] = v[3] * a3; }
-          else if (kind == EK_M2) { r[0] = sigmoidf_(v[0]) * a0; r[1] = sigmoidf_(v[1]) * a1; r[2] = sigmoidf_(v[2]) * a2; r[3] = sigmoidf_(v[3]) * a3; }
-          else {
-            const u32x2 b = ld8(t2 + o);
-            r[0] = bflo(b[0]) * v[0] + a0; r[1] = bfhi(b[0]) * v[1] + a1; r[2] = bflo(b[1]) * v[2] + a2; r[3] = bfhi(b[1]) * v[3] + a3;
-          }
-        }
-        u32x2 w; w[0] = pk2(r[0], r[1]); w[1] = pk2(r[2], r[3]);
-        if (kind == EK_M3) *(u32x2*)(t2 + o) = w; else *(u32x2*)(t1 + o) = w;
-      });
-    } break;
-    case EK_OUT: {
-      epi_for(acc, [&](const int row0, const int col, const f32x4 v) {
-        const int tok = tn * 256 + col, c = tm * 256 + row0;
-        const f32x4 x = *(const f32x4*)(xrow(p, layer, tok) + c);
-        *(f32x4*)(p.out + (size_t)tok * 1024 + c) = x + v;
-      });
-    } break;
-    case EK_FF1: {
-      u16* f = (u16*)(p.ws + WS_FF) + (size_t)tn * 256 * 4096 + tm * 256;
-      epi_for(acc, [&](const int row0, const int col, const f32x4 v) {
-        const float a0 = fmaxf(v[0], 0.f), a1 = fmaxf(v[1], 0.f), a2 = fmaxf(v[2], 0.f), a3 = fmaxf(v[3], 0.f);
-        u32x2 w; w[0] = pk2(a0 * a0, a1 * a1); w[1] = pk2(a2 * a2, a3 * a3);
-        *(u32x2*)(f + (size_t)col * 4096 + row0) = w;
-      });
-    } break;
-    case EK_FF2: {
-      float* o = p.out + (size_t)tn * 256 * 1024 + tm * 256;
-      epi_for(acc, [&](const int row0, const int col, const f32x4 v) {
-        f32x4* q = (f32x4*)(o + (size_t)col * 1024 + row0);
-        *q = *q + v;
-      });
-    } break;
-  }
-}
-
-DI void make_job(const P& p, int layer, int s, int w, int step, Job& jb) {
+        *(u32x4*)(kind == EK_M3 ? t2 : t1) = pack8(r);
+      } break;
+      case EK_OUT: case EK_FF2: {
+        const int tok = tn * 256 + col, cc = tm * 256 + c * 8;
+        const float* x = (kind == EK_OUT) ? xrow(p, layer, tok) + cc : p.out + (size_t)tok * 1024 + cc;
+        float* o = p.out + (size_t)tok * 1024 + cc;
+        const f32x4 x0 = *(const f32x4*)x, x1 = *(const f32x4*)(x + 4);
+        f32x4 o0, o1;
+        float ss = 0.f;
+#pragma unroll
+        for (int i = 0; i < 4; ++i) { o0[i] = x0[i] + f[i]; o1[i] = x1[i] + f[4 + i]; r[i] = o0[i]; r[4 + i] = o1[i]; ss += o0[i] * o0[i] + o1[i] * o1[i]; }
+        *(f32x4*)o = o0; *(f32x4*)(o + 4) = o1;
+        *(u32x4*)((u16*)(p.ws + WS_XN) + (size_t)tok * 1024 + cc) = pack8(r);
+        ss += __shfl_xor(ss, 1); ss += __shfl_xor(ss, 2); ss += __shfl_xor(ss, 4); ss += __shfl_xor(ss, 8); ss += __shfl_xor(ss, 16);
+        if (c == 0) ((float*)(p.ws + WS_SSQ))[(size_t)tm * NT + tok] = ss;
+      } break;
+      case EK_FF1: {
+        const float tr = lrs[col];
+#pragma unroll
+        for (int i = 0; i < 8; ++i) { const float a = fmaxf(f[i] * tr, 0.f); r[i] = a * a; }
+        *(u32x4*)((u16*)(p.ws + WS_FF) + ((size_t)(tn * 16 + tm) << 16) + col * 256 + c * 8) = pack8(r);
+      } break;
+    }
+  }
+  __syncthreads();
+}
+
+DI void make_job(const P& pin, int layer, int s, int w, int step, Job& jb) {
+  struct { unsigned char* ws; } p;
+  p.ws = pin.ws;
+  asm volatile("" : "+s"(p.ws));
   const u16* XN = (const u16*)(p.ws + WS_XN);
-  jb.layer = layer;
+  jb.layer = layer; jb.gsB = 16; jb.tmB = 0;
   if (s == 1) {
     int g = w / 10;
     jb.A = (const u16*)(p.ws + WS_W1T) + ((size_t)layer * 32 + g) * 256 * 512;
@@ -749,19 +820,21 @@
     jb.lda = ASTR; jb.ldb = ASTR; jb.K = ASTR; jb.kind = EK_Y; jb.tm = rt; jb.tn = gc;
     return;
   }
-  const int nft = (s == 0) ? 8 : (s == 7) ? 16 : 4;
+  const int nft = (s == 0) ? 8 : (s == 6) ? 16 : 4;
   int tt, ft; tile_map(w, nft, tt, ft);
   jb.tm = ft; jb.tn = tt;
   jb.lda = 1024; jb.ldb = 1024; jb.K = 1024;
   if (s == 0) {
-    jb.A = (const u16*)(p.ws + WS_WT_IN) + (size_t)layer * 4096 * 1024 + (size_t)ft * 256 * 1024;
-    jb.Bt = XN + (size_t)tt * 256 * 1024; jb.kind = EK_P1;
+    const u16* W = (const u16*)(p.ws + WS_WT_IN) + (size_t)layer * 4096 * 1024 + (size_t)ft * 256 * 1024;
+    const u16* X = XN + (size_t)tt * 256 * 1024;
+    if (ft == 5) { jb.A = X; jb.Bt = W; jb.kind = EK_V; }
+    else { jb.A = W; jb.Bt = X; jb.kind = ft < 4 ? EK_Q : ft == 4 ? EK_K : EK_U; }
   } else if (s == 4) {
     jb.kind = EK_M0 + step;
     if (step < 2) {
       jb.A = (const u16*)(p.ws + (step == 0 ? WS_WT_GB : WS_WT_GA)) + (size_t)layer * 1024 * 512 + (size_t)ft * 256 * 512;
-      jb.Bt = (const u16*)(p.ws + WS_Y) + (size_t)tt * 256 * 512;
-      jb.lda = 512; jb.ldb = 512; jb.K = 512;
+      jb.Bt = (const u16*)(p.ws + WS_Y) + (size_t)tt * 256 * 16;
+      jb.lda = 512; jb.ldb = 16; jb.gsB = NT * 16; jb.K = 512;
     } else if (step < 4) {
       jb.A = (const u16*)(p.ws + WS_WT_IN) + (size_t)layer * 4096 * 1024 + (size_t)((step == 2 ? 3072 : 2048) + ft * 256) * 1024;
       jb.Bt = XN + (size_t)tt * 256 * 1024;
@@ -772,17 +845,17 @@
   } else if (s == 5) {
     jb.A = (const u16*)(p.ws + WS_WT_OUT) + (size_t)layer * 1024 * 1024 + (size_t)ft * 256 * 1024;
     jb.Bt = (const u16*)(p.ws + WS_Q) + (size_t)tt * 256 * 1024; jb.kind = EK_OUT;
-  } else if (s == 7) {
+  } else if (s == 6) {
     jb.A = (const u16*)(p.ws + WS_WT_FF1) + (size_t)layer * 4096 * 1024 + (size_t)ft * 256 * 1024;
     jb.Bt = XN + (size_t)tt * 256 * 1024; jb.kind = EK_FF1;
   } else {
     jb.A = (const u16*)(p.ws + WS_WT_FF2) + (size_t)layer * 1024 * 4096 + (size_t)ft * 256 * 4096;
-    jb.Bt = (const u16*)(p.ws + WS_FF) + (size_t)tt * 256 * 4096;
-    jb.lda = 4096; jb.ldb = 4096; jb.K = 4096; jb.kind = EK_FF2;
-  }
-}
-
-DI void phase_jobs(const P& p, int layer, int s) {
+    jb.Bt = (const u16*)(p.ws + WS_FF) + ((size_t)tt * 16 << 16);
+    jb.lda = 4096; jb.ldb = 256; jb.tmB = 1; jb.K = 4096; jb.kind = EK_FF2;
+  }
+}
+
+DI void phase_jobs(const P& p, int layer, int s, int probe = 0) {
   int nitems, nsteps = 1, nattn = 0;
   switch (s) {
     case 0: nitems = 2560; break;
@@ -790,9 +863,15 @@
     case 3: nitems = 3200; nattn = 2560; break;
     case 4: nitems = 1280; nsteps = 5; break;
     case 5: nitems = 1280; break;
-    case 7: nitems = 5120; break;
+    case 6: nitems = 5120; break;
     default: nitems = 1280; break;
   }
+#if STAGGER_SLEEP
+  if (s != 3) {
+    const int slot = (blockIdx.x >> 3) & 31;
+    for (int i = 0; i < slot; ++i) __builtin_amdgcn_s_sleep(STAGGER_SLEEP);
+  }
+#endif
   for (int w = blockIdx.x; w < nitems; w += gridDim.x) {
     if (w < nattn) {
       int seq_start, L, head, qb;
@@ -811,38 +890,65 @@
       for (int step = 0; step < nsteps; ++step) {
         Job jb;
         make_job(p, layer, s, w - nattn, step, jb);
-        gemm_tile(jb.A, jb.Bt, jb.lda, jb.ldb, jb.K, [&](AccT& acc) { run_epilogue(p, jb, acc); });
+#if PROBE_MASK
+        if (probe == 2 || probe == 3) jb.kind = -1;
+        if (probe == 3) jb.K = jb.K / 2;
+#endif
+        gemm_tile(jb.A, jb.Bt, jb.lda, jb.ldb, jb.gsB, jb.tmB, jb.K, [&](AccT& acc) {
+          int w2 = w - nattn, st2 = step;
+          asm volatile("" : "+s"(w2), "+s"(st2));
+          Job j2;
+          make_job(p, layer, s, w2, st2, j2);
+#if PROBE_MASK
+          if (probe == 2 || probe == 3) j2.kind = -1;
+          if (probe == 4) j2.kind = -2;
+          if (probe == 6) j2.layer |= 256;
+          if (probe == 7) j2.layer |= 512;
+          if (probe == 8) j2.layer |= 1024 | 2048;
+          if (probe == 9) j2.layer |= 1024;
+          if (probe == 10) j2.layer |= 1024 | 4096;
+          if (probe == 11) j2.layer |= 1024 | 8192;
+          if (probe == 12) j2.layer |= 1024 | 2048 | 16384;
+          if (probe == 5) j2.kind = -3;
+#endif
+          run_epilogue(p, j2, acc);
+        });
       }
     }
   }
 }
 
-DI void run_phase(const P& p, int ph) {
-  if (ph == 0) { phase_prep_a(p); return; }
-  if (ph == 1) { phase_prep_b(p); return; }
-  if (ph == 2) { phase_prep_c(p); phase_norm(p, p.in[0], p.in[1], p.in[2]); return; }
-  int layer = (ph - 3) / 10, s = (ph - 3) % 10;
+DI void run_phase(const P& pin, int ph, int probe = 0) {
+  P p = pin;
+  asm volatile("" : "+s"(p.ws), "+s"(p.out));
+  int layer = (ph - 3) / 8, s = (ph - 3) % 8;
   if (s == 2) phase_scan(p, layer);
-  else if (s == 6) phase_norm(p, p.out, p.out + (size_t)NTP * 1024, p.in[18] + layer * 1024);
-  else if (s == 9) phase_norm(p, p.out, p.out + (size_t)NTP * 1024, p.in[2] + (layer + 1) * 1024);
-  else phase_jobs(p, layer, s);
+  else phase_jobs(p, layer, s, probe);
 }
 
 __global__ void __launch_bounds__(512, 2) mega_coop(P p) {
   cg::grid_group grid = cg::this_grid();
-  for (int ph = p.ph_lo; ph < p.ph_hi; ++ph) {
+  phase_prep_a(p);
+  grid.sync();
+  phase_prep_b(p);
+  grid.sync();
+  phase_prep_c(p);
+  phase_convert(p, p.in[0], p.in[1]);
+  grid.sync();
+  for (int ph = 3; ph < NPHASE; ++ph) {
     run_phase(p, ph);
 #if PROBE_MASK
     {
-      const int s_ = ph < 3 ? -1 : (ph - 3) % 10;
+      const int s_ = (ph - 3) % 8;
       bool rep = false;
       if ((PROBE_MASK & 1) && s_ == 3) rep = true;
-      if ((PROBE_MASK & 2) && (s_ == 0 || s_ == 4 || s_ == 7)) rep = true;
-      if ((PROBE_MASK & 4) && (ph < 3 || s_ == 1 || s_ == 2 || s_ == 6 || s_ == 9)) rep = true;
+      if ((PROBE_MASK & 2) && (s_ == 0 || s_ == 4 || s_ == 6)) rep = true;
+      if ((PROBE_MASK & 4) && (s_ == 1 || s_ == 2)) rep = true;
+      if ((PROBE_MASK & 8) && s_ == 6) run_phase(p, ph, (PROBE_MASK >> 4));
       if (rep) run_phase(p, ph);
     }
 #endif
-    if (ph + 1 < p.ph_hi) grid.sync();
+    if (ph + 1 < NPHASE) grid.sync();
   }
 }
 #if N_LAUNCH_MODE == 0
```

Result: faster. 11.19 ms (-3.5%).
